# Performance work log

Hardware: AMD Instinct MI355X
Metric: run time of the kernel (lower is better)

The kernel has to match this reference:

```python
"""Hybrid chunk-causal streaming-encoder block (1 layer) with parallel gated token mixers.

Inputs:
  x : (BATCH, SEQ, D_MODEL) float32 residual stream
  p : (DEPTH, BATCH, SEQ, 256) float32 per-layer input embeddings
  plus per-layer parameters stacked along a leading DEPTH axis and a final norm gain.
Output: (BATCH, SEQ, D_MODEL) float32.

Per layer:
  h = RMSNorm(x)
  one combined input projection h @ w_in -> [diff q | diff k | diff v | MLA c_q | MLA c_kv | MLA k_rope | gate A | gate B]
  branch A: differential attention (partial rotary on first quarter of head dims, theta 5e5)
  branch B: multi-head latent attention (low-rank q and kv, decoupled shared rotary key)
  each branch projected to D_MODEL, merged by per-channel sigmoid gates, one output projection, residual add
  SwiGLU FFN (pre-RMSNorm), residual add
  per-layer embedding: (p[i] @ w_ple) * sigmoid(RMSNorm(x) @ w_ple_gate + b), residual add
Final RMSNorm.
All attention is chunk-causal: key chunk index <= query chunk index (CHUNK = 64).
"""
import math
import jax, jax.numpy as jnp
from jax import lax
import numpy as np

D_MODEL = 1024
BATCH = 16
SEQ = 2048
DEPTH = 1

CHUNK = 64
Q_BLOCK = 128
NORM_EPS = 1e-6
NEG_INF = -1e30

DIFF_HEAD_DIM = 64
DIFF_HEADS = D_MODEL // (2 * DIFF_HEAD_DIM)
DIFF_V_DIM = 2 * DIFF_HEAD_DIM
DIFF_ROT_DIM = DIFF_HEAD_DIM // 4
ROPE_THETA = 500000.0

MLA_HEADS = 8
MLA_NOPE_DIM = 64
MLA_ROPE_DIM = 32
MLA_V_DIM = 64
MLA_Q_LORA = 3 * D_MODEL // 8
MLA_KV_LORA = D_MODEL // 4
MLA_ROPE_THETA = 10000.0

FFN_HIDDEN = ((8 * D_MODEL + 3 * 256 - 1) // (3 * 256)) * 256

PLE_DIM = 256

IN_SPLITS = (
    2 * DIFF_HEADS * DIFF_HEAD_DIM,
    2 * DIFF_HEADS * DIFF_HEAD_DIM,
    DIFF_HEADS * DIFF_V_DIM,
    MLA_Q_LORA,
    MLA_KV_LORA,
    MLA_ROPE_DIM,
    D_MODEL,
    D_MODEL,
)
IN_COLS = sum(IN_SPLITS)
IN_SPLIT_POINTS = [int(c) for c in np.cumsum(IN_SPLITS)[:-1]]


def rmsnorm(x, g):
    xf = x.astype(jnp.float32)
    y = xf * lax.rsqrt(jnp.mean(xf * xf, axis=-1, keepdims=True) + NORM_EPS)
    return (y * g.astype(jnp.float32)).astype(x.dtype)


def apply_rope(x, rot_dim, theta):
    """Rotary (rotate-half) on the first rot_dim channels of x: (B, S, H, d)."""
    seq = x.shape[1]
    half = rot_dim // 2
    pos = jnp.arange(seq, dtype=jnp.float32)
    inv_freq = theta ** (-(jnp.arange(0, rot_dim, 2, dtype=jnp.float32) / rot_dim))
    ang = pos[:, None] * inv_freq[None, :]
    cos = jnp.cos(ang)[None, :, None, :]
    sin = jnp.sin(ang)[None, :, None, :]
    xr = x[..., :rot_dim].astype(jnp.float32)
    x1, x2 = xr[..., :half], xr[..., half:]
    rot = jnp.concatenate([x1 * cos - x2 * sin, x2 * cos + x1 * sin], axis=-1).astype(x.dtype)
    return jnp.concatenate([rot, x[..., rot_dim:]], axis=-1)


def chunk_mask(q_start, seq):
    """(Q_BLOCK, seq) boolean: key chunk <= query chunk."""
    q_chunk = (q_start + jnp.arange(Q_BLOCK)) // CHUNK
    k_chunk = jnp.arange(seq) // CHUNK
    return k_chunk[None, :] <= q_chunk[:, None]


def masked_softmax(scores, mask):
    s = jnp.where(mask, scores.astype(jnp.float32), NEG_INF)
    return jax.nn.softmax(s, axis=-1)


def blocks_to_seq(o):
    """(NB, B, H, Q_BLOCK, d) -> (B, S, H, d)."""
    nb, b, h, qb, d = o.shape
    return jnp.transpose(o, (1, 0, 3, 2, 4)).reshape(b, nb * qb, h, d)


def diff_attention(q1, q2, k1, k2, v, lam):
    """q*, k*: (B, H, S, d); v: (B, H, S, 2d); lam: scalar. Returns (B, S, H, 2d)."""
    seq = q1.shape[2]
    scale = DIFF_HEAD_DIM ** -0.5

    def block(i):
        s0 = i * Q_BLOCK
        mask = chunk_mask(s0, seq)
        qb1 = lax.dynamic_slice_in_dim(q1, s0, Q_BLOCK, axis=2)
        qb2 = lax.dynamic_slice_in_dim(q2, s0, Q_BLOCK, axis=2)
        a1 = masked_softmax(jnp.einsum('bhqd,bhkd->bhqk', qb1, k1).astype(jnp.float32) * scale, mask)
        a2 = masked_softmax(jnp.einsum('bhqd,bhkd->bhqk', qb2, k2).astype(jnp.float32) * scale, mask)
        w = (a1 - lam * a2).astype(v.dtype)
        return jnp.einsum('bhqk,bhkd->bhqd', w, v)

    return blocks_to_seq(lax.map(block, jnp.arange(seq // Q_BLOCK)))


def mla_attention(q_nope, q_rope, k_nope, k_rope, v):
    """q_nope,k_nope: (B,H,S,dn); q_rope: (B,H,S,dr); k_rope: (B,S,dr) shared; v: (B,H,S,dv)."""
    seq = q_nope.shape[2]
    scale = (MLA_NOPE_DIM + MLA_ROPE_DIM) ** -0.5

    def block(i):
        s0 = i * Q_BLOCK
        mask = chunk_mask(s0, seq)
        qn = lax.dynamic_slice_in_dim(q_nope, s0, Q_BLOCK, axis=2)
        qr = lax.dynamic_slice_in_dim(q_rope, s0, Q_BLOCK, axis=2)
        s = (jnp.einsum('bhqd,bhkd->bhqk', qn, k_nope).astype(jnp.float32)
             + jnp.einsum('bhqr,bkr->bhqk', qr, k_rope).astype(jnp.float32)) * scale
        a = masked_softmax(s, mask).astype(v.dtype)
        return jnp.einsum('bhqk,bhkd->bhqd', a, v)

    return blocks_to_seq(lax.map(block, jnp.arange(seq // Q_BLOCK)))


def setup_inputs(seed: int = 0) -> dict:
    key = jax.random.key(seed)
    ks = jax.random.split(key, 32)
    f32 = jnp.float32

    def nrm(k, shape, scale):
        return jax.random.normal(k, shape, f32) * scale

    def gain(k, shape):
        return 1.0 + 0.05 * jax.random.normal(k, shape, f32)

    L, D = DEPTH, D_MODEL
    return {
        "x": nrm(ks[0], (BATCH, SEQ, D), 1.0),
        "p": nrm(ks[1], (DEPTH, BATCH, SEQ, PLE_DIM), 1.0),
        "attn_norm": gain(ks[2], (L, D)),
        "w_in": nrm(ks[3], (L, D, IN_COLS), D ** -0.5),
        "b_gate": nrm(ks[4], (L, 2, D), 0.1),
        "lam_q1": nrm(ks[5], (L, DIFF_HEAD_DIM), 0.1),
        "lam_k1": nrm(ks[6], (L, DIFF_HEAD_DIM), 0.1),
        "lam_q2": nrm(ks[7], (L, DIFF_HEAD_DIM), 0.1),
        "lam_k2": nrm(ks[8], (L, DIFF_HEAD_DIM), 0.1),
        "diff_subln": gain(ks[9], (L, DIFF_V_DIM)),
        "w_o_diff": nrm(ks[10], (L, DIFF_HEADS * DIFF_V_DIM, D), (DIFF_HEADS * DIFF_V_DIM) ** -0.5),
        "q_norm": gain(ks[11], (L, MLA_Q_LORA)),
        "w_uq": nrm(ks[12], (L, MLA_Q_LORA, MLA_HEADS * (MLA_NOPE_DIM + MLA_ROPE_DIM)), MLA_Q_LORA ** -0.5),
        "kv_norm": gain(ks[13], (L, MLA_KV_LORA)),
        "w_ukv": nrm(ks[14], (L, MLA_KV_LORA, MLA_HEADS * (MLA_NOPE_DIM + MLA_V_DIM)), MLA_KV_LORA ** -0.5),
        "w_o_mla": nrm(ks[15], (L, MLA_HEADS * MLA_V_DIM, D), (MLA_HEADS * MLA_V_DIM) ** -0.5),
        "w_out": nrm(ks[16], (L, D, D), D ** -0.5),
        "ffn_norm": gain(ks[17], (L, D)),
        "w_ffn_gate": nrm(ks[18], (L, D, FFN_HIDDEN), D ** -0.5),
        "w_ffn_up": nrm(ks[19], (L, D, FFN_HIDDEN), D ** -0.5),
        "w_ffn_down": nrm(ks[20], (L, FFN_HIDDEN, D), FFN_HIDDEN ** -0.5),
        "ple_norm": gain(ks[21], (L, D)),
        "w_ple_gate": nrm(ks[22], (L, D, D), D ** -0.5),
        "b_ple_gate": nrm(ks[23], (L, D), 0.1),
        "w_ple": nrm(ks[24], (L, PLE_DIM, D), PLE_DIM ** -0.5),
        "final_norm": gain(ks[25], (D,)),
    }


def reference(x, p, attn_norm, w_in, b_gate, lam_q1, lam_k1, lam_q2, lam_k2, diff_subln,
              w_o_diff, q_norm, w_uq, kv_norm, w_ukv, w_o_mla, w_out, ffn_norm,
              w_ffn_gate, w_ffn_up, w_ffn_down, ple_norm, w_ple_gate, b_ple_gate, w_ple,
              final_norm):
    B, S, _ = x.shape
    for i in range(DEPTH):
        h = rmsnorm(x, attn_norm[i])
        proj = jnp.einsum('bsd,dc->bsc', h, w_in[i])
        dq, dk, dv, cq, ckv, kr, ga, gb = jnp.split(proj, IN_SPLIT_POINTS, axis=-1)

        dq = apply_rope(dq.reshape(B, S, 2 * DIFF_HEADS, DIFF_HEAD_DIM), DIFF_ROT_DIM, ROPE_THETA)
        dk = apply_rope(dk.reshape(B, S, 2 * DIFF_HEADS, DIFF_HEAD_DIM), DIFF_ROT_DIM, ROPE_THETA)
        dq = jnp.transpose(dq.reshape(B, S, DIFF_HEADS, 2, DIFF_HEAD_DIM), (3, 0, 2, 1, 4))
        dk = jnp.transpose(dk.reshape(B, S, DIFF_HEADS, 2, DIFF_HEAD_DIM), (3, 0, 2, 1, 4))
        dv = jnp.transpose(dv.reshape(B, S, DIFF_HEADS, DIFF_V_DIM), (0, 2, 1, 3))
        lam_init = 0.8 - 0.6 * math.exp(-0.3 * i)
        lam = (jnp.exp(jnp.sum(lam_q1[i].astype(jnp.float32) * lam_k1[i].astype(jnp.float32)))
               - jnp.exp(jnp.sum(lam_q2[i].astype(jnp.float32) * lam_k2[i].astype(jnp.float32)))
               + lam_init)
        od = diff_attention(dq[0], dq[1], dk[0], dk[1], dv, lam)
        od = rmsnorm(od, diff_subln[i]) * (1.0 - lam_init)
        out_a = jnp.einsum('bsc,cd->bsd', od.reshape(B, S, DIFF_HEADS * DIFF_V_DIM), w_o_diff[i])

        q = jnp.einsum('bsr,rc->bsc', rmsnorm(cq, q_norm[i]), w_uq[i])
        q = q.reshape(B, S, MLA_HEADS, MLA_NOPE_DIM + MLA_ROPE_DIM)
        q_nope = jnp.transpose(q[..., :MLA_NOPE_DIM], (0, 2, 1, 3))
        q_rope = jnp.transpose(apply_rope(q[..., MLA_NOPE_DIM:], MLA_ROPE_DIM, MLA_ROPE_THETA), (0, 2, 1, 3))
        kv = jnp.einsum('bsr,rc->bsc', rmsnorm(ckv, kv_norm[i]), w_ukv[i])
        kv = kv.reshape(B, S, MLA_HEADS, MLA_NOPE_DIM + MLA_V_DIM)
        k_nope = jnp.transpose(kv[..., :MLA_NOPE_DIM], (0, 2, 1, 3))
        v_mla = jnp.transpose(kv[..., MLA_NOPE_DIM:], (0, 2, 1, 3))
        k_rope = apply_rope(kr[:, :, None, :], MLA_ROPE_DIM, MLA_ROPE_THETA)[:, :, 0, :]
        om = mla_attention(q_nope, q_rope, k_nope, k_rope, v_mla)
        out_b = jnp.einsum('bsc,cd->bsd', om.reshape(B, S, MLA_HEADS * MLA_V_DIM), w_o_mla[i])

        merged = jax.nn.sigmoid(ga + b_gate[i, 0]) * out_a + jax.nn.sigmoid(gb + b_gate[i, 1]) * out_b
        x = x + jnp.einsum('bsd,de->bse', merged, w_out[i])

        h = rmsnorm(x, ffn_norm[i])
        hid = jax.nn.silu(jnp.einsum('bsd,df->bsf', h, w_ffn_gate[i])) * jnp.einsum('bsd,df->bsf', h, w_ffn_up[i])
        x = x + jnp.einsum('bsf,fd->bsd', hid, w_ffn_down[i])

        h = rmsnorm(x, ple_norm[i])
        gate = jax.nn.sigmoid(jnp.einsum('bsd,de->bse', h, w_ple_gate[i]) + b_ple_gate[i])
        x = x + jnp.einsum('bsp,pd->bsd', p[i], w_ple[i]) * gate

    return rmsnorm(x, final_norm)
```

## Files before the change

### kernel.hip

```cpp
#include <hip/hip_runtime.h>
#include <hip/hip_cooperative_groups.h>
#include <cstdio>
#include <cstdint>
namespace cg = cooperative_groups;

constexpr int M_TOK = 32768, SEQ_LEN = 2048;
constexpr float NEPS = 1e-6f;
constexpr float LOG2E_F = 1.4426950408889634f;
constexpr float QS_D = 0.125f * LOG2E_F;
constexpr float QS_M = 0.10206207261596575f * LOG2E_F;
namespace pg8 {
#define PG8_LAS __attribute__((address_space(3)))
typedef unsigned short bf16_t;
typedef short bf16x8 __attribute__((ext_vector_type(8)));
typedef float f32x4 __attribute__((ext_vector_type(4)));
typedef unsigned u32x4 __attribute__((ext_vector_type(4)));
constexpr int BM = 256, BK = 64, HALF = 128, HTB = HALF * BK * 2  , STAGE_BYTES = 8 * HTB, NXCD = 8, WGM = 8;

__host__ __device__ __forceinline__ int lds_byte(int r, int c) { const int st = (r >> 4) * 2 + (c >> 5), rr = r & 15, cc = c & 31, ob = rr * 64 + cc * 2; return st * 1024 + (ob ^ (((ob >> 9) & 1) << 5)); }
__host__ __device__ __forceinline__ void stage_rc(int b, int& R, int& C) { const int st = b / 1024, sb = b % 1024, swz = sb ^ (((sb >> 9) & 1) << 5); R = (st >> 1) * 16 + swz / 64; C = (st & 1) * 32 + (swz % 64) / 2; }
__host__ __device__ __forceinline__ int perm32(int rho) { const int n = rho >> 4, i = rho & 15; return 8 * (i >> 2) + 4 * n + (i & 3); }

struct Unit { int pm, pn; };
struct Gemm { const bf16_t* A; const bf16_t* Bt; int M, N, K; };

struct StaticOrder {
    int nM, nN, nwg, G, c;
    __host__ __device__ void init(int M, int N, int G_, int c_) { nM = M / BM; nN = N / BM; nwg = nM * nN; G = G_; c = c_; }
    __host__ __device__ bool next(int i, Unit& u) const {
        const long L = (long)i * G + c; if (L >= nwg) return false;
        int wgid = (int)L; { const int q = nwg / NXCD, r = nwg % NXCD, xcd = wgid % NXCD, off = wgid / NXCD; wgid = (xcd < r ? xcd * (q + 1) : r * (q + 1) + (xcd - r) * q) + off; }
        const int nig = WGM * nN, gid = wgid / nig, fm = gid * WGM, gsz = (nM - fm) < WGM ? (nM - fm) : WGM;
        u.pm = fm + ((wgid % nig) % gsz); u.pn = (wgid % nig) / gsz; return true;
    }
    __device__ __forceinline__ void a_ready(const Unit&) const {}
    __device__ __forceinline__ void done(const Unit&) const {}
};

typedef unsigned u32x4 __attribute__((ext_vector_type(4)));
typedef unsigned u32x2 __attribute__((ext_vector_type(2)));
typedef float f32x2 __attribute__((ext_vector_type(2)));
typedef __bf16 bf16x2_t __attribute__((ext_vector_type(2)));
__device__ __forceinline__ unsigned pk2(float lo, float hi) { f32x2 v = {lo, hi}; bf16x2_t b = __builtin_convertvector(v, bf16x2_t); return __builtin_bit_cast(unsigned, b); }
__device__ __forceinline__ void st8(bf16_t* p, f32x4 a, f32x4 b) { u32x4 w; w.x = pk2(a[0], a[1]); w.y = pk2(a[2], a[3]); w.z = pk2(b[0], b[1]); w.w = pk2(b[2], b[3]); *(u32x4*)p = w; }
__device__ __forceinline__ void st8nt(bf16_t* p, f32x4 a, f32x4 b) { u32x4 w; w.x = pk2(a[0], a[1]); w.y = pk2(a[2], a[3]); w.z = pk2(b[0], b[1]); w.w = pk2(b[2], b[3]); __builtin_nontemporal_store(w, (u32x4*)p); }
__device__ __forceinline__ void ld8(const bf16_t* p, f32x4& a, f32x4& b) { const u32x4 w = *(const u32x4*)p;
    a[0] = __uint_as_float(w.x << 16); a[1] = __uint_as_float(w.x & 0xffff0000u); a[2] = __uint_as_float(w.y << 16); a[3] = __uint_as_float(w.y & 0xffff0000u);
    b[0] = __uint_as_float(w.z << 16); b[1] = __uint_as_float(w.z & 0xffff0000u); b[2] = __uint_as_float(w.w << 16); b[3] = __uint_as_float(w.w & 0xffff0000u); }
__device__ __forceinline__ void up8(const u32x4 w, f32x4& a, f32x4& b) {
    a[0] = __uint_as_float(w.x << 16); a[1] = __uint_as_float(w.x & 0xffff0000u); a[2] = __uint_as_float(w.y << 16); a[3] = __uint_as_float(w.y & 0xffff0000u);
    b[0] = __uint_as_float(w.z << 16); b[1] = __uint_as_float(w.z & 0xffff0000u); b[2] = __uint_as_float(w.w << 16); b[3] = __uint_as_float(w.w & 0xffff0000u); }
__device__ __forceinline__ float sigm(float x) { return __builtin_amdgcn_rcpf(1.f + __expf(-x)); }
__device__ __forceinline__ f32x4 sigm4(f32x4 x) { f32x4 o; o[0] = sigm(x[0]); o[1] = sigm(x[1]); o[2] = sigm(x[2]); o[3] = sigm(x[3]); return o; }
__device__ __forceinline__ float quad_sum(float s) { s += __shfl_xor(s, 16); s += __shfl_xor(s, 32); return s; }
__device__ __forceinline__ float sq4(f32x4 v) { return (v[0] * v[0] + v[1] * v[1]) + (v[2] * v[2] + v[3] * v[3]); }
__device__ __forceinline__ f32x4 rope4(f32x4 v, f32x4 t) { f32x4 o; o[0] = v[0] * t[0] - v[1] * t[1]; o[1] = v[1] * t[0] + v[0] * t[1]; o[2] = v[2] * t[2] - v[3] * t[3]; o[3] = v[3] * t[2] + v[2] * t[3]; return o; }
#define EPI_FENCE() asm volatile("" ::: "memory")
#define EPI_LOOP_AM _Pragma("unroll") for (int ai = 0; ai < 2; ++ai) _Pragma("unroll") for (int m = 0; m < 4; ++m)

struct EpiInProj {
    static constexpr bool PERM = true, AFTER_DRAIN = false, HAS_MID = false;
    bf16_t *QD, *KD, *VD, *SA, *SB, *CKV, *CQ, *KR; float *SSQ, *SSKV; const float* bgate; const float* tabD; const float* tabM;
    __device__ __forceinline__ void operator()(const f32x4 (&acc)[2][2][4][2], const Unit& u, int wr, int wc, int fr, int fq) const {
        const int pn = u.pn, rbase = u.pm * BM + wr * 64 + fr, lc = wc * 32 + fq * 8;
        if (pn < 8) {
            bf16_t* dst = (pn < 4 ? QD : KD) + (pn & 3) * 256 + lc; const float sc = pn < 4 ? QS_D : 1.f;
            const bool rp = ((wc & 1) == 0) && (fq < 2);
            EPI_LOOP_AM { const int row = rbase + ai * HALF + m * 16; f32x4 t0 = {1.f, 0.f, 1.f, 0.f}, t1 = t0;
                if (rp) { const f32x4* tp = (const f32x4*)(tabD + ((size_t)(row & (SEQ_LEN - 1)) * 8 + 4 * fq) * 2); t0 = tp[0]; t1 = tp[1]; }
#pragma unroll
                for (int bj = 0; bj < 2; ++bj) st8(dst + (size_t)row * 1024 + bj * HALF, rope4(acc[ai][bj][m][0], t0) * sc, rope4(acc[ai][bj][m][1], t1) * sc);
                EPI_FENCE(); }
        } else if (pn < 12) {
            bf16_t* dst = VD + (pn - 8) * 256 + lc;
            EPI_LOOP_AM { const int row = rbase + ai * HALF + m * 16;
#pragma unroll
                for (int bj = 0; bj < 2; ++bj) st8(dst + (size_t)row * 1024 + bj * HALF, acc[ai][bj][m][0], acc[ai][bj][m][1]); }
        } else if (pn < 20) {
            const int t = (pn - 12) & 3; bf16_t* dst = (pn < 16 ? SA : SB) + t * 256 + lc; const float* bp = bgate + (pn < 16 ? 0 : 1024) + t * 256 + lc;
            f32x4 b[2][2];
#pragma unroll
            for (int bj = 0; bj < 2; ++bj) { b[bj][0] = *(const f32x4*)(bp + bj * HALF); b[bj][1] = *(const f32x4*)(bp + bj * HALF + 4); }
            EPI_LOOP_AM { const int row = rbase + ai * HALF + m * 16;
#pragma unroll
                for (int bj = 0; bj < 2; ++bj) st8nt(dst + (size_t)row * 1024 + bj * HALF, sigm4(acc[ai][bj][m][0] + b[bj][0]), sigm4(acc[ai][bj][m][1] + b[bj][1])); }
        } else if (pn == 20) {
            EPI_LOOP_AM { const int row = rbase + ai * HALF + m * 16; float s = 0.f;
#pragma unroll
                for (int bj = 0; bj < 2; ++bj) { st8(CKV + (size_t)row * 256 + bj * HALF + lc, acc[ai][bj][m][0], acc[ai][bj][m][1]); s += sq4(acc[ai][bj][m][0]) + sq4(acc[ai][bj][m][1]); }
                s = quad_sum(s); if (fq == 0) SSKV[(size_t)row * 4 + wc] = s; }
        } else if (pn == 21) {
            EPI_LOOP_AM { const int row = rbase + ai * HALF + m * 16; float s = 0.f;
#pragma unroll
                for (int bj = 0; bj < 2; ++bj) { st8(CQ + (size_t)row * 384 + bj * HALF + lc, acc[ai][bj][m][0], acc[ai][bj][m][1]); s += sq4(acc[ai][bj][m][0]) + sq4(acc[ai][bj][m][1]); }
                s = quad_sum(s); if (fq == 0) SSQ[(size_t)row * 8 + wc] = s; }
        } else {
            EPI_LOOP_AM { const int row = rbase + ai * HALF + m * 16;
                st8(CQ + (size_t)row * 384 + 256 + lc, acc[ai][0][m][0], acc[ai][0][m][1]);
                float s = sq4(acc[ai][0][m][0]) + sq4(acc[ai][0][m][1]); s = quad_sum(s); if (fq == 0) SSQ[(size_t)row * 8 + 4 + wc] = s;
                if (wc == 0) { const f32x4* tp = (const f32x4*)(tabM + ((size_t)(row & (SEQ_LEN - 1)) * 16 + 4 * fq) * 2);
                    st8(KR + (size_t)row * 32 + fq * 8, rope4(acc[ai][1][m][0], tp[0]), rope4(acc[ai][1][m][1], tp[1])); }
                EPI_FENCE(); }
        }
    }
};
struct EpiQUp {
    static constexpr bool PERM = true, AFTER_DRAIN = false, HAS_MID = false;
    const float* SSQ; const float* tabM; bf16_t* QM;
    __device__ __forceinline__ void operator()(const f32x4 (&acc)[2][2][4][2], const Unit& u, int wr, int wc, int fr, int fq) const {
        const int rbase = u.pm * BM + wr * 64 + fr, c0 = u.pn * BM + wc * 32 + fq * 8;
        const int hl0 = c0 % 96, hl1 = (c0 + HALF) % 96;
        EPI_LOOP_AM { const int row = rbase + ai * HALF + m * 16;
            const f32x4 s0 = *(const f32x4*)(SSQ + (size_t)row * 8), s1 = *(const f32x4*)(SSQ + (size_t)row * 8 + 4);
            const float rstd = __builtin_amdgcn_rsqf(((s0[0] + s0[1]) + (s0[2] + s0[3]) + (s1[0] + s1[1]) + (s1[2] + s1[3])) * (1.f / 384.f) + NEPS) * QS_M;
            const float* tb = tabM + (size_t)(row & (SEQ_LEN - 1)) * 32;
#pragma unroll
            for (int bj = 0; bj < 2; ++bj) { const int hl = bj ? hl1 : hl0; const bool rp = hl >= 64; const f32x4 id = {1.f, 0.f, 1.f, 0.f};
                const f32x4* tp = (const f32x4*)(tb + (rp ? hl - 64 : 0)); const f32x4 t0 = rp ? tp[0] : id, t1 = rp ? tp[1] : id;
                st8(QM + (size_t)row * 768 + c0 + bj * HALF, rope4(acc[ai][bj][m][0] * rstd, t0), rope4(acc[ai][bj][m][1] * rstd, t1)); EPI_FENCE(); }
            }
    }
};
struct EpiKVUp {
    static constexpr bool PERM = true, AFTER_DRAIN = false, HAS_MID = false;
    const float* SSKV; bf16_t* KVM;
    __device__ __forceinline__ void operator()(const f32x4 (&acc)[2][2][4][2], const Unit& u, int wr, int wc, int fr, int fq) const {
        const int rbase = u.pm * BM + wr * 64 + fr, c0 = u.pn * BM + wc * 32 + fq * 8;
        EPI_LOOP_AM { const int row = rbase + ai * HALF + m * 16;
            const f32x4 s0 = *(const f32x4*)(SSKV + (size_t)row * 4);
            const float rstd = __builtin_amdgcn_rsqf(((s0[0] + s0[1]) + (s0[2] + s0[3])) * (1.f / 256.f) + NEPS);
#pragma unroll
            for (int bj = 0; bj < 2; ++bj) st8(KVM + (size_t)row * 1024 + c0 + bj * HALF, acc[ai][bj][m][0] * rstd, acc[ai][bj][m][1] * rstd);
            EPI_FENCE(); }
    }
};
struct EpiMerge {
    static constexpr bool PERM = true, AFTER_DRAIN = false, HAS_MID = true; static constexpr int MID_T = 16;
    const bf16_t* SA; const bf16_t* SB; bf16_t* MG;
    __device__ __forceinline__ void mid(f32x4 (&acc)[2][2][4][2], const Unit& u, int wr, int wc, int fr, int fq) const {
        int rbase = u.pm * BM + wr * 64 + fr; const int c0 = u.pn * BM + wc * 32 + fq * 8;
        asm volatile("" : "+v"(rbase));
#pragma unroll
        for (int ai = 0; ai < 2; ++ai)
#pragma unroll
            for (int m = 0; m < 4; ++m) { u32x4 ga[2], gb[2];
#pragma unroll
                for (int bj = 0; bj < 2; ++bj) { const size_t o = (size_t)(rbase + ai * HALF + m * 16) * 1024 + c0 + bj * HALF;
                    ga[bj] = __builtin_nontemporal_load((const u32x4*)(SA + o)); gb[bj] = *(const u32x4*)(SB + o); }
                EPI_FENCE();
#pragma unroll
                for (int bj = 0; bj < 2; ++bj) { f32x4 a0, a1, b0, b1; up8(ga[bj], a0, a1); up8(gb[bj], b0, b1);
#pragma unroll
                    for (int e = 0; e < 4; ++e) { acc[ai][bj][m][0][e] *= a0[e] * __builtin_amdgcn_rcpf(b0[e]); acc[ai][bj][m][1][e] *= a1[e] * __builtin_amdgcn_rcpf(b1[e]); } }
                EPI_FENCE(); }
    }
    __device__ __forceinline__ void operator()(const f32x4 (&acc)[2][2][4][2], const Unit& u, int wr, int wc, int fr, int fq) const {
        const int rbase = u.pm * BM + wr * 64 + fr, c0 = u.pn * BM + wc * 32 + fq * 8;
#pragma unroll
        for (int ai = 0; ai < 2; ++ai) { u32x4 g[4][2];
#pragma unroll
            for (int m = 0; m < 4; ++m)
#pragma unroll
                for (int bj = 0; bj < 2; ++bj) g[m][bj] = __builtin_nontemporal_load((const u32x4*)(SB + (size_t)(rbase + ai * HALF + m * 16) * 1024 + c0 + bj * HALF));
            EPI_FENCE();
#pragma unroll
            for (int m = 0; m < 4; ++m)
#pragma unroll
                for (int bj = 0; bj < 2; ++bj) { f32x4 g0, g1; up8(g[m][bj], g0, g1); st8(MG + (size_t)(rbase + ai * HALF + m * 16) * 1024 + c0 + bj * HALF, acc[ai][bj][m][0] * g0, acc[ai][bj][m][1] * g1); }
            EPI_FENCE(); }
    }
};
template <bool RES_BF16> struct EpiResid {
    static constexpr bool PERM = true, AFTER_DRAIN = false, HAS_MID = false;
    const void* res; bf16_t* xb; float* SS;
    __device__ __forceinline__ void operator()(const f32x4 (&acc)[2][2][4][2], const Unit& u, int wr, int wc, int fr, int fq) const {
        const int rbase = u.pm * BM + wr * 64 + fr, c0 = u.pn * BM + wc * 32 + fq * 8;
        if constexpr (RES_BF16) {
#pragma unroll
            for (int ai = 0; ai < 2; ++ai) { u32x4 r[4][2];
#pragma unroll
                for (int m = 0; m < 4; ++m)
#pragma unroll
                    for (int bj = 0; bj < 2; ++bj) r[m][bj] = *(const u32x4*)((const bf16_t*)res + (size_t)(rbase + ai * HALF + m * 16) * 1024 + c0 + bj * HALF);
                EPI_FENCE();
#pragma unroll
                for (int m = 0; m < 4; ++m) { const int row = rbase + ai * HALF + m * 16; float s = 0.f;
#pragma unroll
                    for (int bj = 0; bj < 2; ++bj) { f32x4 r0, r1; up8(r[m][bj], r0, r1); const f32x4 v0 = r0 + acc[ai][bj][m][0], v1 = r1 + acc[ai][bj][m][1];
                        st8(xb + (size_t)row * 1024 + c0 + bj * HALF, v0, v1); s += sq4(v0) + sq4(v1); }
                    s = quad_sum(s); if (fq == 0) SS[(size_t)row * 16 + u.pn * 4 + wc] = s; }
                EPI_FENCE(); }
        } else {
#pragma unroll
            for (int ai = 0; ai < 2; ++ai)
#pragma unroll
                for (int mp = 0; mp < 2; ++mp) { f32x4 r[2][2][2];
#pragma unroll
                    for (int mm = 0; mm < 2; ++mm)
#pragma unroll
                        for (int bj = 0; bj < 2; ++bj) { const float* p = (const float*)res + (size_t)(rbase + ai * HALF + (2 * mp + mm) * 16) * 1024 + c0 + bj * HALF; r[mm][bj][0] = __builtin_nontemporal_load((const f32x4*)p); r[mm][bj][1] = __builtin_nontemporal_load((const f32x4*)(p + 4)); }
                    EPI_FENCE();
#pragma unroll
                    for (int mm = 0; mm < 2; ++mm) { const int m = 2 * mp + mm, row = rbase + ai * HALF + m * 16; float s = 0.f;
#pragma unroll
                        for (int bj = 0; bj < 2; ++bj) { const f32x4 v0 = r[mm][bj][0] + acc[ai][bj][m][0], v1 = r[mm][bj][1] + acc[ai][bj][m][1];
                            st8(xb + (size_t)row * 1024 + c0 + bj * HALF, v0, v1); s += sq4(v0) + sq4(v1); }
                        s = quad_sum(s); if (fq == 0) SS[(size_t)row * 16 + u.pn * 4 + wc] = s; }
                    EPI_FENCE(); }
        }
    }
};
__device__ __forceinline__ float rstd16(const float* ss) { const f32x4 a = *(const f32x4*)ss, b = *(const f32x4*)(ss + 4), c = *(const f32x4*)(ss + 8), d = *(const f32x4*)(ss + 12);
    const f32x4 t = (a + b) + (c + d); return __builtin_amdgcn_rsqf(((t[0] + t[1]) + (t[2] + t[3])) * (1.f / 1024.f) + NEPS); }
struct EpiSwiGLU {
    static constexpr bool PERM = true, AFTER_DRAIN = false, HAS_MID = false;
    const float* SS; bf16_t* HID;
    __device__ __forceinline__ void operator()(const f32x4 (&acc)[2][2][4][2], const Unit& u, int wr, int wc, int fr, int fq) const {
        const int rbase = u.pm * BM + wr * 64 + fr, c0 = u.pn * HALF + wc * 32 + fq * 8;
        EPI_LOOP_AM { const int row = rbase + ai * HALF + m * 16; const float rstd = rstd16(SS + (size_t)row * 16);
            const f32x4 g0 = acc[ai][0][m][0] * rstd, g1 = acc[ai][0][m][1] * rstd, u0 = acc[ai][1][m][0] * rstd, u1 = acc[ai][1][m][1] * rstd;
            st8(HID + (size_t)row * 2816 + c0, g0 * sigm4(g0) * u0, g1 * sigm4(g1) * u1);
            EPI_FENCE(); }
    }
};
struct EpiPleA {
    static constexpr bool PERM = true, AFTER_DRAIN = false, HAS_MID = false;
    bf16_t* T;
    __device__ __forceinline__ void operator()(const f32x4 (&acc)[2][2][4][2], const Unit& u, int wr, int wc, int fr, int fq) const {
        const int rbase = u.pm * BM + wr * 64 + fr, c0 = u.pn * BM + wc * 32 + fq * 8;
        EPI_LOOP_AM { const int row = rbase + ai * HALF + m * 16;
#pragma unroll
            for (int bj = 0; bj < 2; ++bj) st8(T + (size_t)row * 1024 + c0 + bj * HALF, acc[ai][bj][m][0], acc[ai][bj][m][1]); }
    }
};
struct EpiPleB {
    static constexpr bool PERM = true, AFTER_DRAIN = false, HAS_MID = false;
    const float* SS2; const float* bias; const bf16_t* X2; const bf16_t* T2; bf16_t* X3; float* SS3;
    __device__ __forceinline__ void operator()(const f32x4 (&acc)[2][2][4][2], const Unit& u, int wr, int wc, int fr, int fq) const {
        const int rbase = u.pm * BM + wr * 64 + fr, c0 = u.pn * BM + wc * 32 + fq * 8;
#pragma unroll
        for (int ai = 0; ai < 2; ++ai)
#pragma unroll
          for (int mp = 0; mp < 2; ++mp) { u32x4 x[2][2], t[2][2]; float rs[2];
#pragma unroll
            for (int mm = 0; mm < 2; ++mm) { const int row = rbase + ai * HALF + (2 * mp + mm) * 16;
#pragma unroll
                for (int bj = 0; bj < 2; ++bj) { const size_t o = (size_t)row * 1024 + c0 + bj * HALF; x[mm][bj] = *(const u32x4*)(X2 + o); t[mm][bj] = *(const u32x4*)(T2 + o); }
                rs[mm] = rstd16(SS2 + (size_t)row * 16); }
            EPI_FENCE();
#pragma unroll
            for (int mm = 0; mm < 2; ++mm) { const int m = 2 * mp + mm, row = rbase + ai * HALF + m * 16; float s = 0.f;
#pragma unroll
                for (int bj = 0; bj < 2; ++bj) { const f32x4 b0 = *(const f32x4*)(bias + c0 + bj * HALF), b1 = *(const f32x4*)(bias + c0 + bj * HALF + 4);
                    f32x4 x0, x1, t0, t1; up8(x[mm][bj], x0, x1); up8(t[mm][bj], t0, t1);
                    const f32x4 v0 = x0 + t0 * sigm4(acc[ai][bj][m][0] * rs[mm] + b0), v1 = x1 + t1 * sigm4(acc[ai][bj][m][1] * rs[mm] + b1);
                    st8(X3 + (size_t)row * 1024 + c0 + bj * HALF, v0, v1); s += sq4(v0) + sq4(v1); }
                s = quad_sum(s); if (fq == 0) SS3[(size_t)row * 16 + u.pn * 4 + wc] = s; }
            EPI_FENCE(); }
    }
};
template <class Epi, class Sched, bool ALIGN_EPI = false, bool SP2 = false>
__device__ __forceinline__ void gemm_phase(PG8_LAS unsigned char* lds, const Gemm g, const Sched& S, const Epi& E) {
    int tid_ = threadIdx.x; asm volatile("" : "+v"(tid_)); const int tid = tid_, wid = __builtin_amdgcn_readfirstlane(tid >> 6), lane = tid & 63, wr = wid >> 2, wc = wid & 3, fr = lane & 15, fq = lane >> 4;
    const int K = g.K, nt = K / BK;
    unsigned voffA[2], voffB[2];
#pragma unroll
    for (int i = 0; i < 2; ++i) { int R, C; stage_rc(tid * 16 + i * 8192, R, C); const int Rb = Epi::PERM ? ((R & ~31) + perm32(R & 31)) : R;
        voffA[i] = (unsigned)(R * K + C) * 2u; voffB[i] = (unsigned)(Rb * K + C) * 2u; }
    const size_t kstep = (size_t)(BK * 2);
    const size_t hstep = (size_t)HALF * K * 2;
    const size_t tstep = 2 * hstep;
    const unsigned ldsw = (unsigned)wid * 1024u;
    const int aoff = lds_byte(wr * 64 + fr, fq * 8), boff = lds_byte(wc * 32 + fr, fq * 8);
#define PG8_SA(b, h) (((b) * 2 + (h)) * HTB)
#define PG8_SB(b, h) ((4 + (b) * 2 + (h)) * HTB)
#define PG8_STAGE(bufoff, gbase, voff) do { _Pragma("unroll") for (int _i = 0; _i < 2; ++_i) \
        __builtin_amdgcn_global_load_lds((const unsigned*)((const char*)(gbase) + (voff)[_i]), (PG8_LAS unsigned*)(lds + (bufoff) + ldsw + _i * 8192), 16, 0, 0); } while (0)
#define PG8_LDA(dst, b, h) do { _Pragma("unroll") for (int m = 0; m < 4; ++m) _Pragma("unroll") for (int k = 0; k < 2; ++k) dst[m][k] = *(const PG8_LAS bf16x8*)(lds + PG8_SA(b, h) + aoff + m * 2048 + k * 1024); } while (0)
#define PG8_LDB(dst, b, h) do { _Pragma("unroll") for (int n = 0; n < 2; ++n) _Pragma("unroll") for (int k = 0; k < 2; ++k) dst[n][k] = *(const PG8_LAS bf16x8*)(lds + PG8_SB(b, h) + boff + n * 2048 + k * 1024); } while (0)
#define PG8_MMA(ai, bj, At, Bt) do { __builtin_amdgcn_s_setprio(1); _Pragma("unroll") for (int m = 0; m < 4; ++m) _Pragma("unroll") for (int n = 0; n < 2; ++n) _Pragma("unroll") for (int k = 0; k < 2; ++k) \
        acc[ai][bj][m][n] = __builtin_amdgcn_mfma_f32_16x16x32_bf16(Bt[n][k], At[m][k], acc[ai][bj][m][n], 0, 0, 0); __builtin_amdgcn_s_setprio(0); } while (0)
#define PG8_WAIT_V(n) asm volatile("s_waitcnt vmcnt(" #n ")" ::: "memory")
#define PG8_WAIT_L(n) asm volatile("s_waitcnt lgkmcnt(" #n ")" ::: "memory")
#define PG8_BAR __builtin_amdgcn_s_barrier()
#define PG8_SCHED __builtin_amdgcn_sched_barrier(0)
    Unit cur, nxt; int ui = 0;
    if (!S.next(0, cur)) return;
    f32x4 acc[2][2][4][2];
#pragma unroll
    for (int a = 0; a < 2; ++a)
#pragma unroll
        for (int b = 0; b < 2; ++b)
#pragma unroll
            for (int m = 0; m < 4; ++m)
#pragma unroll
                for (int n = 0; n < 2; ++n) acc[a][b][m][n] = (f32x4){0.f, 0.f, 0.f, 0.f};
    bf16x8 At[4][2], B0[2][2], B1[2][2];
    const char* cA = (const char*)g.A + (size_t)cur.pm * tstep; const char* cB = (const char*)g.Bt + (size_t)cur.pn * tstep;
    S.a_ready(cur);
    if constexpr (SP2) {
        PG8_STAGE(PG8_SB(0, 0), cB, voffB); PG8_STAGE(PG8_SB(0, 1), cB + hstep, voffB); PG8_STAGE(PG8_SA(0, 0), cA, voffA); PG8_STAGE(PG8_SA(0, 1), cA + hstep, voffA);
        if (wr == 1) PG8_BAR;
        PG8_WAIT_V(2); PG8_BAR;
        PG8_STAGE(PG8_SB(1, 0), cB + kstep, voffB); PG8_STAGE(PG8_SA(1, 0), cA + kstep, voffA); PG8_STAGE(PG8_SB(1, 1), cB + hstep + kstep, voffB);
        PG8_WAIT_V(6); PG8_BAR;
    } else {
        PG8_STAGE(PG8_SB(0, 0), cB, voffB); PG8_STAGE(PG8_SA(0, 0), cA, voffA); PG8_STAGE(PG8_SB(0, 1), cB + hstep, voffB); PG8_STAGE(PG8_SA(0, 1), cA + hstep, voffA);
        if (wr == 1) PG8_BAR;
        PG8_WAIT_V(4); PG8_BAR;
        PG8_STAGE(PG8_SB(1, 0), cB + kstep, voffB); PG8_STAGE(PG8_SA(1, 0), cA + kstep, voffA); PG8_STAGE(PG8_SB(1, 1), cB + hstep + kstep, voffB);
        PG8_WAIT_V(6); PG8_BAR;
    }
    for (;;) {
        const bool has_next = S.next(ui + 1, nxt);
        const char* nA = has_next ? (const char*)g.A + (size_t)nxt.pm * tstep : cA; const char* nB = has_next ? (const char*)g.Bt + (size_t)nxt.pn * tstep : cB;
        for (int t = 0; t < nt; t += 2) {
            if constexpr (Epi::HAS_MID) { if (t == Epi::MID_T) { __builtin_amdgcn_sched_barrier(0); E.mid(acc, cur, wr, wc, fr, fq); __builtin_amdgcn_sched_barrier(0); } }
            const bool last = (t == nt - 2);
            const char* a1 = cA + (size_t)(t + 1) * kstep;
            const char* a2 = last ? nA : cA + (size_t)(t + 2) * kstep; const char* b2 = last ? nB : cB + (size_t)(t + 2) * kstep;
            const char* a3 = a2 + kstep; const char* b3 = b2 + kstep;
            if (last && has_next) S.a_ready(nxt);
            if constexpr (SP2) {
            PG8_LDB(B0, 0, 0); PG8_LDB(B1, 0, 1); PG8_SCHED; PG8_LDA(At, 0, 0); PG8_STAGE(PG8_SA(1, 1), a1 + hstep, voffA);
            PG8_WAIT_V(8); PG8_WAIT_L(0); PG8_BAR; PG8_MMA(0, 0, At, B0); PG8_MMA(0, 1, At, B1); PG8_BAR; PG8_SCHED;
            PG8_LDA(At, 0, 1); PG8_STAGE(PG8_SB(0, 0), b2, voffB); PG8_STAGE(PG8_SB(0, 1), b2 + hstep, voffB); PG8_STAGE(PG8_SA(0, 0), a2, voffA);
            PG8_WAIT_V(8); PG8_WAIT_L(0); PG8_BAR; PG8_MMA(1, 0, At, B0); PG8_MMA(1, 1, At, B1); PG8_BAR; PG8_SCHED;
            PG8_LDB(B0, 1, 0); PG8_LDB(B1, 1, 1); PG8_SCHED; PG8_LDA(At, 1, 0); PG8_STAGE(PG8_SA(0, 1), a2 + hstep, voffA);
            PG8_WAIT_V(8); PG8_WAIT_L(0); PG8_BAR; PG8_MMA(0, 0, At, B0); PG8_MMA(0, 1, At, B1); PG8_BAR; PG8_SCHED;
            PG8_LDA(At, 1, 1); PG8_STAGE(PG8_SB(1, 0), b3, voffB); PG8_STAGE(PG8_SB(1, 1), b3 + hstep, voffB); PG8_STAGE(PG8_SA(1, 0), a3, voffA);
            PG8_WAIT_V(8); PG8_WAIT_L(0); PG8_BAR; PG8_MMA(1, 0, At, B0); PG8_MMA(1, 1, At, B1); PG8_BAR; PG8_SCHED;
            } else {
            PG8_LDB(B0, 0, 0); PG8_SCHED; PG8_LDA(At, 0, 0); PG8_STAGE(PG8_SA(1, 1), a1 + hstep, voffA);
            PG8_WAIT_L(8); PG8_BAR; PG8_WAIT_L(0); PG8_MMA(0, 0, At, B0); PG8_BAR; PG8_SCHED;
            PG8_LDB(B1, 0, 1); PG8_STAGE(PG8_SB(0, 0), b2, voffB);
            PG8_BAR; PG8_WAIT_L(0); PG8_MMA(0, 1, At, B1); PG8_BAR;
            PG8_LDA(At, 0, 1); PG8_STAGE(PG8_SA(0, 0), a2, voffA);
            PG8_BAR; PG8_WAIT_L(0); PG8_MMA(1, 0, At, B0); PG8_BAR; PG8_SCHED;
            PG8_STAGE(PG8_SB(0, 1), b2 + hstep, voffB);
            PG8_WAIT_V(6); PG8_BAR; PG8_MMA(1, 1, At, B1); PG8_BAR;
            PG8_LDB(B0, 1, 0); PG8_SCHED; PG8_LDA(At, 1, 0); PG8_STAGE(PG8_SA(0, 1), a2 + hstep, voffA);
            PG8_WAIT_L(8); PG8_BAR; PG8_WAIT_L(0); PG8_MMA(0, 0, At, B0); PG8_BAR; PG8_SCHED;
            PG8_LDB(B1, 1, 1); PG8_STAGE(PG8_SB(1, 0), b3, voffB);
            PG8_BAR; PG8_WAIT_L(0); PG8_MMA(0, 1, At, B1); PG8_BAR;
            PG8_LDA(At, 1, 1); PG8_STAGE(PG8_SA(1, 0), a3, voffA);
            PG8_BAR; PG8_WAIT_L(0); PG8_MMA(1, 0, At, B0); PG8_BAR; PG8_SCHED;
            PG8_STAGE(PG8_SB(1, 1), b3 + hstep, voffB);
            PG8_WAIT_V(6); PG8_BAR; PG8_MMA(1, 1, At, B1); PG8_BAR;
            }
        }
        if constexpr (ALIGN_EPI) { if (wr == 0) PG8_BAR; }
        if constexpr (!Epi::AFTER_DRAIN) { E(acc, cur, wr, wc, fr, fq); S.done(cur); }
        if (!has_next) break;
#pragma unroll
        for (int a = 0; a < 2; ++a)
#pragma unroll
            for (int b = 0; b < 2; ++b)
#pragma unroll
                for (int m = 0; m < 4; ++m)
#pragma unroll
                    for (int n = 0; n < 2; ++n) acc[a][b][m][n] = (f32x4){0.f, 0.f, 0.f, 0.f};
        cur = nxt; cA = nA; cB = nB; ++ui;
        if constexpr (ALIGN_EPI) { if (wr == 1) PG8_BAR; }
    }
    PG8_WAIT_V(0);
    if constexpr (!ALIGN_EPI) { if (wr == 0) PG8_BAR; }
    PG8_BAR;
    if constexpr (Epi::AFTER_DRAIN) { E.fused(acc, cur, wr, wc, fr, fq, lds, wid, lane); S.done(cur); }
#undef PG8_SA
#undef PG8_SB
#undef PG8_STAGE
#undef PG8_LDA
#undef PG8_LDB
#undef PG8_MMA
#undef PG8_WAIT_V
#undef PG8_WAIT_L
#undef PG8_BAR
#undef PG8_SCHED
}
}
namespace att {
#define ATT_LAS __attribute__((address_space(3)))
typedef unsigned short bf16_t;
typedef short bf16x8 __attribute__((ext_vector_type(8)));
typedef short s16x4 __attribute__((ext_vector_type(4)));
typedef float f32x16 __attribute__((ext_vector_type(16)));
typedef float f32x4 __attribute__((ext_vector_type(4)));
typedef unsigned u32x4 __attribute__((ext_vector_type(4)));
typedef unsigned u32x2 __attribute__((ext_vector_type(2)));
constexpr int KB0 = 0, KBSZ = 12288, VB0 = 24576, VBSZ = 16384;
__device__ __forceinline__ float swap_max(float m) { auto rr = __builtin_amdgcn_permlane32_swap(__float_as_uint(m), __float_as_uint(m), false, false); return fmaxf(__uint_as_float(rr[0]), __uint_as_float(rr[1])); }
__device__ __forceinline__ float swap_sum(float m) { auto rr = __builtin_amdgcn_permlane32_swap(__float_as_uint(m), __float_as_uint(m), false, false); return __uint_as_float(rr[0]) + __uint_as_float(rr[1]); }
__device__ __forceinline__ s16x4 vtr(const ATT_LAS char* p) { return __builtin_bit_cast(s16x4, __builtin_amdgcn_ds_read_tr16_b64_v4i16((ATT_LAS s16x4*)p)); }
__device__ __forceinline__ float max3f(float a, float b, float c) { float r; asm("v_max3_f32 %0, %1, %2, %3" : "=v"(r) : "v"(a), "v"(b), "v"(c)); return r; }
__device__ __forceinline__ int crow(int r, int hi) { return (r & 3) + 8 * (r >> 2) + 4 * hi; }

template <int DQK, int DV, bool MLA>
__device__ __forceinline__ void attn_pass(ATT_LAS char* lds, const bf16_t* qp, const bf16_t* kg, const bf16_t* krg, const bf16_t* vg, int NT, int myNT, f32x16 (&o)[DV / 32], float& linv) {
    int tid_ = threadIdx.x; asm volatile("" : "+v"(tid_)); const int tid = tid_, lane = tid & 63, wid = __builtin_amdgcn_readfirstlane(tid >> 6), r32 = lane & 31, hi = lane >> 5;
    bf16x8 qr[DQK / 16];
#pragma unroll
    for (int d0 = 0; d0 < DQK / 16; ++d0) qr[d0] = *(const bf16x8*)(qp + d0 * 16);
    const bf16_t* ksrc = kg + (size_t)lane * 1024 + wid * 8;
    const bf16_t* krsrc = krg + (size_t)lane * 32 + (wid & 3) * 8;
    const bf16_t* vsrc = vg + (size_t)(16 * (wid & 3) + (lane >> 2)) * 1024 + (wid >> 2) * 32 + (lane & 3) * 8;
    const int sto = wid * 1024 + lane * 16;
    u32x4 kr0 = {0u, 0u, 0u, 0u}, kr1 = kr0, vr0 = kr0, vr1 = kr0;
#define ATT_LOAD(t) do { kr0 = *(const u32x4*)(ksrc + (size_t)(t) * 65536); if (MLA) { if (wid < 4) kr1 = *(const u32x4*)(krsrc + (size_t)(t) * 2048); } \
        vr0 = *(const u32x4*)(vsrc + (size_t)(t) * 65536); if (DV == 128) vr1 = *(const u32x4*)(vsrc + (size_t)(t) * 65536 + 64); } while (0)
#define ATT_STORE(b) do { *(ATT_LAS u32x4*)(lds + KB0 + (b) * KBSZ + sto) = kr0; if (MLA) { if (wid < 4) *(ATT_LAS u32x4*)(lds + KB0 + (b) * KBSZ + 8192 + sto) = kr1; } \
        *(ATT_LAS u32x4*)(lds + VB0 + (b) * VBSZ + sto) = vr0; if (DV == 128) *(ATT_LAS u32x4*)(lds + VB0 + (b) * VBSZ + 8192 + sto) = vr1; } while (0)
#pragma unroll
    for (int i = 0; i < DV / 32; ++i)
#pragma unroll
        for (int r = 0; r < 16; ++r) o[i][r] = 0.f;
    float mref = 0.f, lsum = 0.f;
    ATT_LOAD(0); ATT_STORE(0); __syncthreads();
    for (int t = 0; t < NT; ++t) {
        const int b = t & 1;
        if (t + 1 < NT) ATT_LOAD(t + 1);
        if (t < myNT) {
            const ATT_LAS char* kp = lds + KB0 + b * KBSZ + hi * 1024 + r32 * 16;
            f32x16 p0, p1;
#pragma unroll
            for (int r = 0; r < 16; ++r) { p0[r] = -mref; p1[r] = -mref; }
#pragma unroll
            for (int d0 = 0; d0 < DQK / 16; ++d0) {
                const bf16x8 k0 = *(const ATT_LAS bf16x8*)(kp + d0 * 2048), k1 = *(const ATT_LAS bf16x8*)(kp + d0 * 2048 + 512);
                p0 = __builtin_amdgcn_mfma_f32_32x32x16_bf16(k0, qr[d0], p0, 0, 0, 0);
                p1 = __builtin_amdgcn_mfma_f32_32x32x16_bf16(k1, qr[d0], p1, 0, 0, 0);
            }
            asm volatile("s_nop 15\n\ts_nop 7" : "+v"(p0), "+v"(p1));
            float mxa = max3f(p0[0], p0[1], p1[0]), mxb = max3f(p0[2], p0[3], p1[1]); mxa = max3f(mxa, p1[2], p1[3]);
#pragma unroll
            for (int r = 4; r < 16; r += 4) { mxa = max3f(mxa, p0[r], p0[r + 1]); mxb = max3f(mxb, p0[r + 2], p0[r + 3]); mxa = max3f(mxa, p1[r], p1[r + 1]); mxb = max3f(mxb, p1[r + 2], p1[r + 3]); }
            float mx = swap_max(max3f(mxa, mxb, mxb));
            if (__any(mx > 8.f)) {
                const float dl = fmaxf(mx, 0.f), al = __builtin_amdgcn_exp2f(-dl);
                lsum *= al;
#pragma unroll
                for (int i = 0; i < DV / 32; ++i)
#pragma unroll
                    for (int r = 0; r < 16; ++r) o[i][r] *= al;
#pragma unroll
                for (int r = 0; r < 16; ++r) { p0[r] -= dl; p1[r] -= dl; }
                mref += dl;
            }
            float ls = 0.f;
#pragma unroll
            for (int r = 0; r < 16; ++r) { p0[r] = __builtin_amdgcn_exp2f(p0[r]); p1[r] = __builtin_amdgcn_exp2f(p1[r]); ls += p0[r] + p1[r]; }
            lsum += ls;
            u32x4 pw[4];
#pragma unroll
            for (int j = 0; j < 4; ++j) { pw[0][j] = pg8::pk2(p0[2 * j], p0[2 * j + 1]); pw[1][j] = pg8::pk2(p0[8 + 2 * j], p0[9 + 2 * j]); pw[2][j] = pg8::pk2(p1[2 * j], p1[2 * j + 1]); pw[3][j] = pg8::pk2(p1[8 + 2 * j], p1[9 + 2 * j]); }
            const ATT_LAS char* vp = lds + VB0 + b * VBSZ + ((lane >> 4) & 1) * 32 + (lane & 3) * 8 + (4 * hi + ((lane & 15) >> 2)) * 64;
#pragma unroll
            for (int i = 0; i < DV / 32; ++i)
#pragma unroll
                for (int ks = 0; ks < 4; ++ks) {
                    const s16x4 lo = vtr(vp + i * 4096 + ks * 1024), hh = vtr(vp + i * 4096 + ks * 1024 + 512);
                    const bf16x8 vf = {lo[0], lo[1], lo[2], lo[3], hh[0], hh[1], hh[2], hh[3]};
                    o[i] = __builtin_amdgcn_mfma_f32_32x32x16_bf16(vf, __builtin_bit_cast(bf16x8, pw[ks]), o[i], 0, 0, 0);
                }
        }
        if (t + 1 < NT) ATT_STORE(b ^ 1);
        __syncthreads();
    }
    linv = __builtin_amdgcn_rcpf(swap_sum(lsum));
#undef ATT_LOAD
#undef ATT_STORE
}

__device__ __forceinline__ void qk_softmax64(const ATT_LAS char* kbuf, const ATT_LAS char* qimg, float& mref, float& lsum, f32x16 (&o)[4], u32x4 (&pw)[4], int r32, int hi) {
    const ATT_LAS char* kp = kbuf + hi * 1024 + r32 * 16;
    f32x16 p0, p1;
#pragma unroll
    for (int r = 0; r < 16; ++r) { p0[r] = -mref; p1[r] = -mref; }
#pragma unroll
    for (int d0 = 0; d0 < 4; ++d0) {
        const bf16x8 k0 = *(const ATT_LAS bf16x8*)(kp + d0 * 2048), k1 = *(const ATT_LAS bf16x8*)(kp + d0 * 2048 + 512), q = *(const ATT_LAS bf16x8*)(qimg + d0 * 1024);
        p0 = __builtin_amdgcn_mfma_f32_32x32x16_bf16(k0, q, p0, 0, 0, 0);
        p1 = __builtin_amdgcn_mfma_f32_32x32x16_bf16(k1, q, p1, 0, 0, 0);
    }
    asm volatile("s_nop 15\n\ts_nop 7" : "+v"(p0), "+v"(p1));
    float mxa = max3f(p0[0], p0[1], p1[0]), mxb = max3f(p0[2], p0[3], p1[1]); mxa = max3f(mxa, p1[2], p1[3]);
#pragma unroll
    for (int r = 4; r < 16; r += 4) { mxa = max3f(mxa, p0[r], p0[r + 1]); mxb = max3f(mxb, p0[r + 2], p0[r + 3]); mxa = max3f(mxa, p1[r], p1[r + 1]); mxb = max3f(mxb, p1[r + 2], p1[r + 3]); }
    const float mx = swap_max(max3f(mxa, mxb, mxb));
    if (__any(mx > 8.f)) {
        const float dl = fmaxf(mx, 0.f), al = __builtin_amdgcn_exp2f(-dl);
        lsum *= al;
#pragma unroll
        for (int i = 0; i < 4; ++i)
#pragma unroll
            for (int r = 0; r < 16; ++r) o[i][r] *= al;
#pragma unroll
        for (int r = 0; r < 16; ++r) { p0[r] -= dl; p1[r] -= dl; }
        mref += dl;
    }
    float ls = 0.f;
#pragma unroll
    for (int r = 0; r < 16; ++r) { p0[r] = __builtin_amdgcn_exp2f(p0[r]); p1[r] = __builtin_amdgcn_exp2f(p1[r]); ls += p0[r] + p1[r]; }
    lsum += ls;
#pragma unroll
    for (int j = 0; j < 4; ++j) { pw[0][j] = pg8::pk2(p0[2 * j], p0[2 * j + 1]); pw[1][j] = pg8::pk2(p0[8 + 2 * j], p0[9 + 2 * j]); pw[2][j] = pg8::pk2(p1[2 * j], p1[2 * j + 1]); pw[3][j] = pg8::pk2(p1[8 + 2 * j], p1[9 + 2 * j]); }
}
__device__ __forceinline__ void diff_unit(ATT_LAS char* lds, int b, int h, int qb, const bf16_t* QD, const bf16_t* KD, const bf16_t* VD, bf16_t* OD, const float* subln, float lam) {
    int tid_ = threadIdx.x; asm volatile("" : "+v"(tid_)); const int tid = tid_, lane = tid & 63, wid = __builtin_amdgcn_readfirstlane(tid >> 6), r32 = lane & 31, hi = lane >> 5;
    const size_t row0 = (size_t)b * SEQ_LEN, qrow = row0 + qb * 256 + wid * 32 + r32;
    const int NT = 4 * qb + 4, myNT = 4 * qb + (wid >> 1) + 1;
    constexpr int DKB0 = 0, DKBSZ = 16384, DVB0 = 32768, DVBSZ = 16384;
    ATT_LAS char* qimg = lds + 65536 + wid * 8192 + hi * 512 + r32 * 16;
    { const bf16_t* qp = QD + qrow * 1024 + (2 * h) * 64 + hi * 8;
#pragma unroll
      for (int d0 = 0; d0 < 4; ++d0) { *(ATT_LAS bf16x8*)(qimg + d0 * 1024) = *(const bf16x8*)(qp + d0 * 16); *(ATT_LAS bf16x8*)(qimg + 4096 + d0 * 1024) = *(const bf16x8*)(qp + 64 + d0 * 16); } }
    const bf16_t* ksrc = KD + row0 * 1024 + (2 * h) * 64 + (size_t)lane * 1024 + wid * 8;
    const bf16_t* vsrc = VD + row0 * 1024 + h * 128 + (size_t)(16 * (wid & 3) + (lane >> 2)) * 1024 + (wid >> 2) * 32 + (lane & 3) * 8;
    const int sto = wid * 1024 + lane * 16;
    const int vlane = ((lane >> 4) & 1) * 32 + (lane & 3) * 8 + (4 * hi + ((lane & 15) >> 2)) * 64;
    u32x4 ka, kb, va, vb;
#define DF_LOAD(t) do { ka = *(const u32x4*)(ksrc + (size_t)(t) * 65536); kb = *(const u32x4*)(ksrc + (size_t)(t) * 65536 + 64); va = *(const u32x4*)(vsrc + (size_t)(t) * 65536); vb = *(const u32x4*)(vsrc + (size_t)(t) * 65536 + 64); } while (0)
#define DF_STORE(bf) do { *(ATT_LAS u32x4*)(lds + DKB0 + (bf) * DKBSZ + sto) = ka; *(ATT_LAS u32x4*)(lds + DKB0 + (bf) * DKBSZ + 8192 + sto) = kb; \
        *(ATT_LAS u32x4*)(lds + DVB0 + (bf) * DVBSZ + sto) = va; *(ATT_LAS u32x4*)(lds + DVB0 + (bf) * DVBSZ + 8192 + sto) = vb; } while (0)
    f32x16 o1[4], o2[4];
#pragma unroll
    for (int i = 0; i < 4; ++i)
#pragma unroll
        for (int r = 0; r < 16; ++r) { o1[i][r] = 0.f; o2[i][r] = 0.f; }
    float m1 = 0.f, l1 = 0.f, m2 = 0.f, l2 = 0.f;
    DF_LOAD(0); DF_STORE(0); __syncthreads();
    for (int t = 0; t < NT; ++t) {
        const int bf = t & 1;
        if (t + 1 < NT) DF_LOAD(t + 1);
        if (t < myNT) {
            u32x4 pwa[4], pwb[4];
            qk_softmax64(lds + DKB0 + bf * DKBSZ, qimg, m1, l1, o1, pwa, r32, hi);
            qk_softmax64(lds + DKB0 + bf * DKBSZ + 8192, qimg + 4096, m2, l2, o2, pwb, r32, hi);
            const ATT_LAS char* vp = lds + DVB0 + bf * DVBSZ + vlane;
#pragma unroll
            for (int i = 0; i < 4; ++i)
#pragma unroll
                for (int ks = 0; ks < 4; ++ks) {
                    const s16x4 lo = vtr(vp + i * 4096 + ks * 1024), hh = vtr(vp + i * 4096 + ks * 1024 + 512);
                    const bf16x8 vf = {lo[0], lo[1], lo[2], lo[3], hh[0], hh[1], hh[2], hh[3]};
                    o1[i] = __builtin_amdgcn_mfma_f32_32x32x16_bf16(vf, __builtin_bit_cast(bf16x8, pwa[ks]), o1[i], 0, 0, 0);
                    o2[i] = __builtin_amdgcn_mfma_f32_32x32x16_bf16(vf, __builtin_bit_cast(bf16x8, pwb[ks]), o2[i], 0, 0, 0);
                }
        }
        if (t + 1 < NT) DF_STORE(bf ^ 1);
        __syncthreads();
    }
#undef DF_LOAD
#undef DF_STORE
    const float li1 = __builtin_amdgcn_rcpf(swap_sum(l1)), c2 = lam * __builtin_amdgcn_rcpf(swap_sum(l2)); float ss = 0.f;
#pragma unroll
    for (int i = 0; i < 4; ++i)
#pragma unroll
        for (int r = 0; r < 16; ++r) { const float v = o1[i][r] * li1 - o2[i][r] * c2; o1[i][r] = v; ss += v * v; }
    ss = swap_sum(ss);
    const float rstd = __builtin_amdgcn_rsqf(ss * (1.f / 128.f) + NEPS) * 0.8f;
    bf16_t* op = OD + qrow * 1536 + h * 128 + 4 * hi;
#pragma unroll
    for (int i = 0; i < 4; ++i)
#pragma unroll
        for (int rq = 0; rq < 4; ++rq) { const int dv = 32 * i + 8 * rq; const f32x4 g = *(const f32x4*)(subln + dv + 4 * hi);
            u32x2 w; w.x = pg8::pk2(o1[i][4 * rq] * rstd * g[0], o1[i][4 * rq + 1] * rstd * g[1]); w.y = pg8::pk2(o1[i][4 * rq + 2] * rstd * g[2], o1[i][4 * rq + 3] * rstd * g[3]);
            *(u32x2*)(op + dv) = w; }
}
__device__ __forceinline__ void mla_unit(ATT_LAS char* lds, int b, int h, int qb, const bf16_t* QM, const bf16_t* KVM, const bf16_t* KR, bf16_t* OM) {
    int tid_ = threadIdx.x; asm volatile("" : "+v"(tid_)); const int tid = tid_, lane = tid & 63, wid = __builtin_amdgcn_readfirstlane(tid >> 6), r32 = lane & 31, hi = lane >> 5;
    const size_t row0 = (size_t)b * SEQ_LEN, qrow = row0 + qb * 256 + wid * 32 + r32;
    const int NT = 4 * qb + 4, myNT = 4 * qb + (wid >> 1) + 1;
    f32x16 o[2]; float li;
    attn_pass<96, 64, true>(lds, QM + qrow * 768 + h * 96 + hi * 8, KVM + row0 * 1024 + h * 128, KR + row0 * 32, KVM + row0 * 1024 + h * 128 + 64, NT, myNT, o, li);
    bf16_t* op = OM + qrow * 1536 + 1024 + h * 64 + 4 * hi;
#pragma unroll
    for (int i = 0; i < 2; ++i)
#pragma unroll
        for (int rq = 0; rq < 4; ++rq) { const int dv = 32 * i + 8 * rq;
            u32x2 w; w.x = pg8::pk2(o[i][4 * rq] * li, o[i][4 * rq + 1] * li); w.y = pg8::pk2(o[i][4 * rq + 2] * li, o[i][4 * rq + 3] * li);
            *(u32x2*)(op + dv) = w; }
}
}
#define LAS __attribute__((address_space(3)))
typedef unsigned short bf16;
typedef float f32x4 __attribute__((ext_vector_type(4)));
typedef unsigned v4u __attribute__((ext_vector_type(4)));
typedef unsigned v2u __attribute__((ext_vector_type(2)));
constexpr int NWAVES = 8, LDS_BYTES = 147456;
constexpr size_t MiB = 1ull << 20;
constexpr size_t WS_TABD = 0, WS_TABM = 128 * 1024, WS_LAM = 384 * 1024, WS_BAR = 512 * 1024;
constexpr size_t WS_SSQ = 1 * MiB, WS_SSKV = 2 * MiB, WS_SS1 = 3 * MiB, WS_SS2 = 5 * MiB, WS_SS3 = 7 * MiB;
constexpr size_t WS_WIN = 10 * MiB, WS_WGU = WS_WIN + 5888ull * 1024 * 2, WS_WDN = WS_WGU + 5632ull * 1024 * 2, WS_WOD = WS_WDN + 1024ull * 2816 * 2, WS_WOUT = WS_WOD + 2 * MiB,
                 WS_WPG = WS_WOUT + 2 * MiB, WS_WOM = WS_WPG + 2 * MiB, WS_WUQ = WS_WOM + 1 * MiB, WS_WUKV = WS_WUQ + 768ull * 384 * 2, WS_WPLE = WS_WUKV + 1024ull * 256 * 2, WS_WEND = WS_WPLE + 1024ull * 256 * 2;
static_assert(WS_WEND <= 47 * MiB, "weights");
constexpr size_t WS_PB = 47 * MiB;
constexpr size_t WS_XN = 64 * MiB, WS_QM = 64 * MiB, WS_X1B = 64 * MiB;
constexpr size_t WS_QD = 128 * MiB, WS_KD = 192 * MiB, WS_VD = 256 * MiB, WS_KVM = 320 * MiB;
constexpr size_t WS_T = 192 * MiB, WS_MG = 320 * MiB;
constexpr size_t WS_HID = 128 * MiB, WS_X2B = 304 * MiB;
constexpr size_t WS_X3B = 384 * MiB, WS_T2B = 448 * MiB;
constexpr size_t WS_CKV = 384 * MiB, WS_CQ = 400 * MiB, WS_ODM = 384 * MiB, WS_KR = 480 * MiB, WS_WCAT = 482 * MiB;
constexpr size_t WS_END = 512 * MiB;

#define XB_TMO      128
#define XB_XCNT(j)  (256  + 64 * (j))
#define XB_XSUB(j)  (1280 + 64 * (j))
#define XB_XGEN(j)  (2304 + 64 * (j))
#define XB_TOP      3328
#define XB_TOPGEN   3392
#define XCD_BAR_WORDS 3456
#define XB_SPIN_CAP (1u << 18)

__device__ __forceinline__ unsigned xb_ld(unsigned* p)              { return __hip_atomic_load(p, __ATOMIC_RELAXED, __HIP_MEMORY_SCOPE_AGENT); }
__device__ __forceinline__ unsigned xb_add(unsigned* p, unsigned v) { return __hip_atomic_fetch_add(p, v, __ATOMIC_RELAXED, __HIP_MEMORY_SCOPE_AGENT); }
__device__ __forceinline__ unsigned xb_xcc_id() { return (unsigned)__builtin_amdgcn_s_getreg((3 << 11) | 20) & 0xFu; }
#define XB_SPIN(cond, bar) do { unsigned _sp = 0; while (cond) { __builtin_amdgcn_s_sleep(1); \
    if ((++_sp & 255u) == 0u) { if (xb_ld(&(bar)[XB_TMO])) break; if (_sp > XB_SPIN_CAP) { atomicAdd(&(bar)[XB_TMO], 1u); break; } } } } while (0)

struct XcdBarrier {
    unsigned* bar; unsigned x;
    volatile LAS unsigned* st;
};

__device__ __forceinline__ XcdBarrier xcd_barrier_post(unsigned* bar, volatile LAS unsigned* st) {
    XcdBarrier b; b.bar = bar; b.x = xb_xcc_id(); b.st = st;
    if (threadIdx.x == 0) (void)xb_add(&bar[XB_XCNT(b.x)], 1u);
    return b;
}
__device__ __forceinline__ void xcd_barrier_complete(unsigned* bar, unsigned x, unsigned& nloc, unsigned& nx) {
    const unsigned G = gridDim.x * gridDim.y * gridDim.z;
    unsigned sum, cnt, mine, sp = 0u;
    for (;;) {
        sum = 0u; cnt = 0u; mine = 0u;
#pragma unroll
        for (unsigned j = 0; j < 16; ++j) { const unsigned c = xb_ld(&bar[XB_XCNT(j)]); sum += c; cnt += (c > 0u) ? 1u : 0u; mine = (j == x) ? c : mine; }
        if (sum == G) break;
        __builtin_amdgcn_s_sleep(1);
        if ((++sp & 255u) == 0u) { if (xb_ld(&bar[XB_TMO])) break; if (sp > XB_SPIN_CAP) { atomicAdd(&bar[XB_TMO], 1u); break; } }
    }
    nloc = mine > 0u ? mine : 1u; nx = cnt > 0u ? cnt : 1u;
}

__device__ __forceinline__ void xcd_barrier(const XcdBarrier& b) {
    asm volatile("s_waitcnt vmcnt(0)" ::: "memory");
    __syncthreads();
    if (threadIdx.x == 0) {
        unsigned* bar = b.bar;
        __builtin_amdgcn_s_waitcnt(0);
        unsigned nloc = b.st[0], nx = b.st[1];
        if (nloc == 0u) { xcd_barrier_complete(bar, b.x, nloc, nx); b.st[0] = nloc; b.st[1] = nx; }
        const unsigned old = xb_add(&bar[XB_XSUB(b.x)], 1u);
        const unsigned gen = old / nloc;
        if (old + 1u == (gen + 1u) * nloc) {
            __builtin_amdgcn_fence(__ATOMIC_RELEASE, "agent");
            asm volatile("s_waitcnt vmcnt(0)" ::: "memory");
            const unsigned og = xb_add(&bar[XB_TOP], 1u);
            const unsigned tg = og / nx;
            if (og + 1u == (tg + 1u) * nx) xb_add(&bar[XB_TOPGEN], 1u);
            else XB_SPIN(xb_ld(&bar[XB_TOPGEN]) == tg, bar);
            __builtin_amdgcn_fence(__ATOMIC_ACQUIRE, "agent");
            xb_add(&bar[XB_XGEN(b.x)], 1u);
            asm volatile("s_waitcnt vmcnt(0)" ::: "memory");
        } else {
            XB_SPIN(xb_ld(&bar[XB_XGEN(b.x)]) == gen, bar);
            __builtin_amdgcn_fence(__ATOMIC_ACQUIRE, "agent");
            asm volatile("s_waitcnt vmcnt(0)" ::: "memory");
        }
    }
    __syncthreads();
}

struct Args {
    const float *x, *p, *attn_norm, *w_in, *b_gate, *lam_q1, *lam_k1, *lam_q2, *lam_k2, *diff_subln, *w_o_diff, *q_norm, *w_uq, *kv_norm, *w_ukv, *w_o_mla, *w_out, *ffn_norm,
        *w_ffn_gate, *w_ffn_up, *w_ffn_down, *ple_norm, *w_ple_gate, *b_ple_gate, *w_ple, *final_norm;
    float* out; unsigned char* ws;
};

__device__ __forceinline__ float wave_sum(float v) {
#pragma unroll
    for (int o = 1; o < 64; o <<= 1) v += __shfl_xor(v, o);
    return v;
}
__device__ __forceinline__ void wprep_item(int kind, const float* W, const float* W2, int ld, int K, int Nout, const float* gain, bf16* WT, int item, LAS float* scr, int lane) {
    const int nnb = Nout / 32, kb = item / nnb, nb = item % nnb, k0 = kb * 64, n0 = nb * 32, nl = lane & 31, ks = lane >> 5, n = n0 + nl;
    const float* base = W; int col = n;
    if (kind == 1) {
        if (n < 2048) { const int hl = n & 63; col = (n & ~63) + (hl < 16 ? ((hl & 1) ? (hl >> 1) + 8 : (hl >> 1)) : hl); }
        else if (n < 3072) col = n;
        else if (n < 5120) col = 3744 + (n - 3072);
        else if (n < 5376) col = 3456 + (n - 5120);
        else if (n < 5760) col = 3072 + (n - 5376);
        else if (n < 5792) { const int hl = n - 5760; col = 3712 + ((hl & 1) ? (hl >> 1) + 16 : (hl >> 1)); }
        else col = -1;
    } else if (kind == 2) { const int h = n / 96, hl = n % 96; int s = hl; if (hl >= 64) { const int r = hl - 64; s = 64 + ((r & 1) ? (r >> 1) + 16 : (r >> 1)); } col = h * 96 + s;
    } else if (kind == 3) { const int pn = n >> 8, r = n & 255; if (r < 128) col = pn * 128 + r; else { base = W2; col = pn * 128 + (r - 128); } }
    const float* src = base + (size_t)(k0 + ks) * ld + (col >= 0 ? col : 0);
    float v[32];
#pragma unroll
    for (int i = 0; i < 32; ++i) v[i] = __builtin_nontemporal_load(src + (size_t)(2 * i) * ld);
    if (col < 0) {
#pragma unroll
        for (int i = 0; i < 32; ++i) v[i] = 0.f;
    }
    if (gain) { const float* gp = gain + k0 + ks;
#pragma unroll
        for (int i = 0; i < 32; ++i) v[i] *= gp[2 * i]; }
#pragma unroll
    for (int i = 0; i < 32; ++i) scr[(2 * i + ks) * 33 + nl] = v[i];
    asm volatile("s_waitcnt lgkmcnt(0)" ::: "memory");
    const int c = lane & 7;
#pragma unroll
    for (int j = 0; j < 4; ++j) { const int nn = (lane >> 3) + 8 * j; const LAS float* s = scr + (8 * c) * 33 + nn;
        v4u o; o.x = pg8::pk2(s[0], s[33]); o.y = pg8::pk2(s[2 * 33], s[3 * 33]); o.z = pg8::pk2(s[4 * 33], s[5 * 33]); o.w = pg8::pk2(s[6 * 33], s[7 * 33]);
        *(v4u*)(WT + (size_t)(n0 + nn) * K + k0 + 8 * c) = o; }
    asm volatile("s_waitcnt lgkmcnt(0)" ::: "memory");
}

#define WSP(T, off) ((T*)(a.ws + (off)))
#define tabD WSP(float, WS_TABD)
#define tabM WSP(float, WS_TABM)
#define lamp WSP(float, WS_LAM)
#define SSQ WSP(float, WS_SSQ)
#define SSKV WSP(float, WS_SSKV)
#define SS1 WSP(float, WS_SS1)
#define SS2 WSP(float, WS_SS2)
#define SS3 WSP(float, WS_SS3)
#define Win WSP(bf16, WS_WIN)
#define Wgu WSP(bf16, WS_WGU)
#define Wdn WSP(bf16, WS_WDN)
#define Wod WSP(bf16, WS_WOD)
#define Wout WSP(bf16, WS_WOUT)
#define Wpg WSP(bf16, WS_WPG)
#define Wom WSP(bf16, WS_WOM)
#define Wuq WSP(bf16, WS_WUQ)
#define Wukv WSP(bf16, WS_WUKV)
#define Wple WSP(bf16, WS_WPLE)
#define PB WSP(bf16, WS_PB)
#define XN WSP(bf16, WS_XN)
#define QM WSP(bf16, WS_QM)
#define X1B WSP(bf16, WS_X1B)
#define QD WSP(bf16, WS_QD)
#define KD WSP(bf16, WS_KD)
#define VD WSP(bf16, WS_VD)
#define KVM WSP(bf16, WS_KVM)
#define MG WSP(bf16, WS_MG)
#define HID WSP(bf16, WS_HID)
#define X2B WSP(bf16, WS_X2B)
#define CKV WSP(bf16, WS_CKV)
#define CQ WSP(bf16, WS_CQ)
#define KR WSP(bf16, WS_KR)
#define ODM WSP(bf16, WS_ODM)
#define Wcat WSP(bf16, WS_WCAT)
#define TBUF WSP(bf16, WS_T)
#define X3B WSP(bf16, WS_X3B)
#define T2B WSP(bf16, WS_T2B)
#define SA ((bf16*)a.out)
#define SB ((bf16*)a.out + (size_t)M_TOK * 1024)
template <class E> __device__ __forceinline__ void run_gemm(LAS unsigned char* lds, const bf16* A, const bf16* Bt, int N, int K, const E& e) {
    asm volatile("" : "+s"(K));
    pg8::Gemm g{A, Bt, M_TOK, N, K}; pg8::StaticOrder S; S.init(M_TOK, N, (int)gridDim.x, (int)blockIdx.x);
    pg8::gemm_phase<E, pg8::StaticOrder, true, true>(lds, g, S, e);
}

__global__ void __launch_bounds__(NWAVES * 64, 2) fwd_megakernel(Args a) {
    extern __shared__ __attribute__((aligned(16))) unsigned char lds_raw[];
    cg::grid_group grid = cg::this_grid();
    LAS unsigned char* lds = (LAS unsigned char*)lds_raw;
    int tid0_ = threadIdx.x; asm volatile("" : "+v"(tid0_)); const int tid = tid0_, lane = tid & 63, wave = __builtin_amdgcn_readfirstlane(tid >> 6);
    const int G = gridDim.x, gw = blockIdx.x * NWAVES + wave, NGW = G * NWAVES;
    volatile LAS unsigned* bst = (volatile LAS unsigned*)(lds + (LDS_BYTES - 64));
    if (tid < 2) bst[tid] = 0u;
    __syncthreads();
    const XcdBarrier xbar = xcd_barrier_post((unsigned*)(a.ws + WS_BAR), bst);
#if !defined(SKIP_P0)
    {
        LAS float* scr = (LAS float*)(lds + wave * 8448);
        constexpr int I0 = 16 * 184, I1 = I0 + 16 * 176, I2 = I1 + 44 * 32, I3 = I2 + 512, I4 = I3 + 512, I5 = I4 + 512, I6 = I5 + 256, I7 = I6 + 144, I8 = I7 + 128, I9 = I8 + 128;
        for (int it = gw; it < I9; it += NGW) {
            if (it < I0)      wprep_item(1, a.w_in, nullptr, 5792, 1024, 5888, nullptr, Win, it, scr, lane);
            else if (it < I1) wprep_item(3, a.w_ffn_gate, a.w_ffn_up, 2816, 1024, 5632, a.ffn_norm, Wgu, it - I0, scr, lane);
            else if (it < I2) wprep_item(0, a.w_ffn_down, nullptr, 1024, 2816, 1024, nullptr, Wdn, it - I1, scr, lane);
            else if (it < I3) wprep_item(0, a.w_o_diff, nullptr, 1024, 1536, 1024, nullptr, Wcat, it - I2, scr, lane);
            else if (it < I4) wprep_item(0, a.w_out, nullptr, 1024, 1024, 1024, nullptr, Wout, it - I3, scr, lane);
            else if (it < I5) wprep_item(0, a.w_ple_gate, nullptr, 1024, 1024, 1024, a.ple_norm, Wpg, it - I4, scr, lane);
            else if (it < I6) wprep_item(0, a.w_o_mla, nullptr, 1024, 1536, 1024, nullptr, Wcat + 1024, it - I5, scr, lane);
            else if (it < I7) wprep_item(2, a.w_uq, nullptr, 768, 384, 768, a.q_norm, Wuq, it - I6, scr, lane);
            else if (it < I8) wprep_item(0, a.w_ukv, nullptr, 1024, 256, 1024, a.kv_norm, Wukv, it - I7, scr, lane);
            else              wprep_item(0, a.w_ple, nullptr, 1024, 256, 1024, nullptr, Wple, it - I8, scr, lane);
        }
        for (int r0 = gw * 4; r0 < M_TOK; r0 += NGW * 4) {
            f32x4 v[4][4]; float s[4];
#pragma unroll
            for (int q = 0; q < 4; ++q) { const f32x4* xr = (const f32x4*)(a.x + (size_t)(r0 + q) * 1024) + lane; s[q] = 0.f;
#pragma unroll
                for (int j = 0; j < 4; ++j) v[q][j] = __builtin_nontemporal_load(xr + 64 * j); }
            f32x4 pq[4];
#pragma unroll
            for (int q = 0; q < 4; ++q) pq[q] = __builtin_nontemporal_load((const f32x4*)(a.p + (size_t)(r0 + q) * 256) + lane);
#pragma unroll
            for (int q = 0; q < 4; ++q) {
#pragma unroll
                for (int j = 0; j < 4; ++j) s[q] += pg8::sq4(v[q][j]);
                const float rstd = __builtin_amdgcn_rsqf(wave_sum(s[q]) * (1.f / 1024.f) + NEPS);
                v2u* o8 = (v2u*)(XN + (size_t)(r0 + q) * 1024) + lane;
#pragma unroll
                for (int j = 0; j < 4; ++j) { const f32x4 g = ((const f32x4*)a.attn_norm)[lane + 64 * j]; const f32x4 y = v[q][j] * rstd * g; v2u w; w.x = pg8::pk2(y[0], y[1]); w.y = pg8::pk2(y[2], y[3]); o8[64 * j] = w; }
                v2u wp; wp.x = pg8::pk2(pq[q][0], pq[q][1]); wp.y = pg8::pk2(pq[q][2], pq[q][3]); ((v2u*)(PB + (size_t)(r0 + q) * 256))[lane] = wp; }
        }
        { const int gt = blockIdx.x * 512 + tid, GT = G * 512;
          for (int i = gt; i < 2048 * 24; i += GT) {
              const int pos = i / 24, f = i % 24; const bool dm = f < 8; const int fi = dm ? f : f - 8;
              const float invf = dm ? __builtin_amdgcn_exp2f(-18.931568569324174f * (float)fi * 0.125f) : __builtin_amdgcn_exp2f(-13.287712379549449f * (float)fi * 0.0625f);
              const float ang = (float)pos * invf; const double rev = (double)ang * 0.15915494309189535; const float fr = (float)(rev - floor(rev));
              const float cs = __builtin_amdgcn_cosf(fr), sn = __builtin_amdgcn_sinf(fr);
              float* dst = dm ? tabD + ((size_t)pos * 8 + fi) * 2 : tabM + ((size_t)pos * 16 + fi) * 2; dst[0] = cs; dst[1] = sn;
          }
          if (blockIdx.x == 0 && wave == 0) { const float s1 = wave_sum(a.lam_q1[lane] * a.lam_k1[lane]), s2 = wave_sum(a.lam_q2[lane] * a.lam_k2[lane]); if (lane == 0) lamp[0] = __expf(s1) - __expf(s2) + 0.2f; }
        }
    }
    xcd_barrier(xbar);
    if (a.ws == nullptr) grid.sync();
    #endif

#if !defined(SKIP_P1)
    { pg8::EpiInProj e{QD, KD, VD, SA, SB, CKV, CQ, KR, SSQ, SSKV, a.b_gate, tabD, tabM}; run_gemm(lds, XN, Win, 5888, 1024, e); }
    xcd_barrier(xbar);
    #endif

#if !defined(SKIP_P2)
    { pg8::EpiQUp e{SSQ, tabM, QM}; run_gemm(lds, CQ, Wuq, 768, 384, e); }
    { pg8::EpiKVUp e{SSKV, KVM}; run_gemm(lds, CKV, Wukv, 1024, 256, e); }
    xcd_barrier(xbar);
    #endif

#if !defined(SKIP_P3)
    {
        const float lam = lamp[0];
        for (int i = blockIdx.x; i < 2048; i += G) {
            const int type = i >> 10, rem = i & 1023, j = rem >> 8, half = (rem >> 7) & 1, bh = rem & 127;
            const int qb = half ? (j == 0 ? 6 : j == 1 ? 4 : j == 2 ? 3 : 1) : (j == 0 ? 7 : j == 1 ? 5 : j == 2 ? 2 : 0);
            if (type == 0) att::diff_unit((ATT_LAS char*)lds, bh >> 3, bh & 7, qb, QD, KD, VD, ODM, a.diff_subln, lam);
            else           att::mla_unit((ATT_LAS char*)lds, bh >> 3, bh & 7, qb, QM, KVM, KR, ODM);
        }
    }
    xcd_barrier(xbar);
    #endif

#if !defined(SKIP_P4)
    { pg8::EpiMerge e{SA, SB, MG}; run_gemm(lds, ODM, Wcat, 1024, 1536, e); }
    xcd_barrier(xbar);
    #endif

#if !defined(SKIP_P5)
    { pg8::EpiResid<false> e{a.x, X1B, SS1}; run_gemm(lds, MG, Wout, 1024, 1024, e); }
    xcd_barrier(xbar);
    #endif

#if !defined(SKIP_P6)
    { pg8::EpiSwiGLU e{SS1, HID}; run_gemm(lds, X1B, Wgu, 5632, 1024, e); }
    xcd_barrier(xbar);
    #endif

#if !defined(SKIP_P7)
    { pg8::EpiResid<true> e{X1B, X2B, SS2}; run_gemm(lds, HID, Wdn, 1024, 2816, e); }
    xcd_barrier(xbar);
    #endif

#if !defined(SKIP_P8)
    { pg8::EpiPleA e{T2B}; run_gemm(lds, PB, Wple, 1024, 256, e); }
    { pg8::EpiPleB e{SS2, a.b_ple_gate, X2B, T2B, X3B, SS3}; run_gemm(lds, X2B, Wpg, 1024, 1024, e); }
    xcd_barrier(xbar);
    #endif

#if !defined(SKIP_P9)
    { int t9_ = threadIdx.x; asm volatile("" : "+v"(t9_)); const int lane = t9_ & 63, gw = blockIdx.x * NWAVES + __builtin_amdgcn_readfirstlane(t9_ >> 6), NGW = gridDim.x * NWAVES;
    for (int r0 = gw * 4; r0 < M_TOK; r0 += NGW * 4) {
        v4u w[4][2]; float s[4];
#pragma unroll
        for (int q = 0; q < 4; ++q) { const v4u* xr = (const v4u*)(X3B + (size_t)(r0 + q) * 1024) + lane; w[q][0] = xr[0]; w[q][1] = xr[64]; s[q] = (lane < 16) ? SS3[(size_t)(r0 + q) * 16 + lane] : 0.f; }
#pragma unroll
        for (int q = 0; q < 4; ++q) { const float rstd = __builtin_amdgcn_rsqf(wave_sum(s[q]) * (1.f / 1024.f) + NEPS);
#pragma unroll
            for (int j = 0; j < 2; ++j) { const int c = (lane + 64 * j) * 8; const f32x4 g0 = *(const f32x4*)(a.final_norm + c), g1 = *(const f32x4*)(a.final_norm + c + 4); const v4u ww = w[q][j];
                f32x4 x0, x1; x0[0] = __uint_as_float(ww.x << 16); x0[1] = __uint_as_float(ww.x & 0xffff0000u); x0[2] = __uint_as_float(ww.y << 16); x0[3] = __uint_as_float(ww.y & 0xffff0000u);
                x1[0] = __uint_as_float(ww.z << 16); x1[1] = __uint_as_float(ww.z & 0xffff0000u); x1[2] = __uint_as_float(ww.w << 16); x1[3] = __uint_as_float(ww.w & 0xffff0000u);
                float* o = a.out + (size_t)(r0 + q) * 1024 + c; __builtin_nontemporal_store(x0 * rstd * g0, (f32x4*)o); __builtin_nontemporal_store(x1 * rstd * g1, (f32x4*)(o + 4)); } }
    } }
#endif
}

extern "C" void kernel_launch(void* const* d_in, const int* in_sizes, int n_in, void* d_out, int out_size, void* d_ws, size_t ws_size, hipStream_t stream) {
    static int grid = 0;
    if (grid == 0) {
        if (n_in != 26 || out_size != M_TOK * 1024 || ws_size < WS_END) { fprintf(stderr, "kernel_launch: unexpected shapes (n_in %d out %d ws %zu)\n", n_in, out_size, ws_size); grid = -1; return; }
        int dev = 0, cus = 0, per_cu = 0;
        (void)hipGetDevice(&dev); (void)hipDeviceGetAttribute(&cus, hipDeviceAttributeMultiprocessorCount, dev);
        (void)hipFuncSetAttribute((const void*)fwd_megakernel, hipFuncAttributeMaxDynamicSharedMemorySize, LDS_BYTES);
        if (hipOccupancyMaxActiveBlocksPerMultiprocessor(&per_cu, (const void*)fwd_megakernel, NWAVES * 64, LDS_BYTES) != hipSuccess || per_cu < 1) per_cu = 1;
        (void)hipGetLastError();
        grid = cus * per_cu;
    }
    if (grid < 0) return;
    Args a{};
    const float** f = (const float**)&a;
    for (int i = 0; i < 26; ++i) f[i] = (const float*)d_in[i];
    a.out = (float*)d_out; a.ws = (unsigned char*)d_ws;
    (void)hipMemsetAsync((char*)d_ws + WS_BAR, 0, 16384, stream);
    void* args[] = {&a};
    hipError_t e = hipLaunchCooperativeKernel((const void*)fwd_megakernel, dim3(grid), dim3(NWAVES * 64), args, LDS_BYTES, stream);
    if (e != hipSuccess) fprintf(stderr, "cooperative launch failed: %s (grid %d)\n", hipGetErrorString(e), grid);
}
```

Measured before the change: 1.742 ms.

## Remap B-tile column permutation so each wave owns contiguous 64-column output spans

Changes the permuted B-row mapping in the GEMM so a wave's two N-fragments are 32 columns apart instead of 128. Each wave then writes a contiguous 64-column span, and every epilogue's column offsets, the rope and gate handling, and the SwiGLU weight interleave are adjusted to match. The goal is more contiguous, better-coalesced epilogue stores and loads, plus simpler rope masking. The risk is subtle indexing errors across many epilogues and weight-prep paths.

After: 1.745 ms, median of 2. Within noise of the previous version (+0.1%).

```diff
diff --git a/kernel.hip b/kernel.hip
--- a/kernel.hip
+++ b/kernel.hip
@@ -62,44 +62,47 @@
     static constexpr bool PERM = true, AFTER_DRAIN = false, HAS_MID = false;
     bf16_t *QD, *KD, *VD, *SA, *SB, *CKV, *CQ, *KR; float *SSQ, *SSKV; const float* bgate; const float* tabD; const float* tabM;
     __device__ __forceinline__ void operator()(const f32x4 (&acc)[2][2][4][2], const Unit& u, int wr, int wc, int fr, int fq) const {
-        const int pn = u.pn, rbase = u.pm * BM + wr * 64 + fr, lc = wc * 32 + fq * 8;
+        const int pn = u.pn, rbase = u.pm * BM + wr * 64 + fr, lc = wc * 64 + fq * 8;
         if (pn < 8) {
             bf16_t* dst = (pn < 4 ? QD : KD) + (pn & 3) * 256 + lc; const float sc = pn < 4 ? QS_D : 1.f;
-            const bool rp = ((wc & 1) == 0) && (fq < 2);
+            const bool rp = fq < 2;
             EPI_LOOP_AM { const int row = rbase + ai * HALF + m * 16; f32x4 t0 = {1.f, 0.f, 1.f, 0.f}, t1 = t0;
                 if (rp) { const f32x4* tp = (const f32x4*)(tabD + ((size_t)(row & (SEQ_LEN - 1)) * 8 + 4 * fq) * 2); t0 = tp[0]; t1 = tp[1]; }
-#pragma unroll
-                for (int bj = 0; bj < 2; ++bj) st8(dst + (size_t)row * 1024 + bj * HALF, rope4(acc[ai][bj][m][0], t0) * sc, rope4(acc[ai][bj][m][1], t1) * sc);
+                st8(dst + (size_t)row * 1024, rope4(acc[ai][0][m][0], t0) * sc, rope4(acc[ai][0][m][1], t1) * sc);
+                st8(dst + (size_t)row * 1024 + 32, acc[ai][1][m][0] * sc, acc[ai][1][m][1] * sc);
                 EPI_FENCE(); }
         } else if (pn < 12) {
             bf16_t* dst = VD + (pn - 8) * 256 + lc;
             EPI_LOOP_AM { const int row = rbase + ai * HALF + m * 16;
 #pragma unroll
-                for (int bj = 0; bj < 2; ++bj) st8(dst + (size_t)row * 1024 + bj * HALF, acc[ai][bj][m][0], acc[ai][bj][m][1]); }
+                for (int bj = 0; bj < 2; ++bj) st8(dst + (size_t)row * 1024 + bj * 32, acc[ai][bj][m][0], acc[ai][bj][m][1]); }
         } else if (pn < 20) {
             const int t = (pn - 12) & 3; bf16_t* dst = (pn < 16 ? SA : SB) + t * 256 + lc; const float* bp = bgate + (pn < 16 ? 0 : 1024) + t * 256 + lc;
             f32x4 b[2][2];
 #pragma unroll
-            for (int bj = 0; bj < 2; ++bj) { b[bj][0] = *(const f32x4*)(bp + bj * HALF); b[bj][1] = *(const f32x4*)(bp + bj * HALF + 4); }
+            for (int bj = 0; bj < 2; ++bj) { b[bj][0] = *(const f32x4*)(bp + bj * 32); b[bj][1] = *(const f32x4*)(bp + bj * 32 + 4); }
             EPI_LOOP_AM { const int row = rbase + ai * HALF + m * 16;
 #pragma unroll
-                for (int bj = 0; bj < 2; ++bj) st8nt(dst + (size_t)row * 1024 + bj * HALF, sigm4(acc[ai][bj][m][0] + b[bj][0]), sigm4(acc[ai][bj][m][1] + b[bj][1])); }
+                for (int bj = 0; bj < 2; ++bj) st8nt(dst + (size_t)row * 1024 + bj * 32, sigm4(acc[ai][bj][m][0] + b[bj][0]), sigm4(acc[ai][bj][m][1] + b[bj][1])); }
         } else if (pn == 20) {
             EPI_LOOP_AM { const int row = rbase + ai * HALF + m * 16; float s = 0.f;
 #pragma unroll
-                for (int bj = 0; bj < 2; ++bj) { st8(CKV + (size_t)row * 256 + bj * HALF + lc, acc[ai][bj][m][0], acc[ai][bj][m][1]); s += sq4(acc[ai][bj][m][0]) + sq4(acc[ai][bj][m][1]); }
+                for (int bj = 0; bj < 2; ++bj) { st8(CKV + (size_t)row * 256 + bj * 32 + lc, acc[ai][bj][m][0], acc[ai][bj][m][1]); s += sq4(acc[ai][bj][m][0]) + sq4(acc[ai][bj][m][1]); }
                 s = quad_sum(s); if (fq == 0) SSKV[(size_t)row * 4 + wc] = s; }
         } else if (pn == 21) {
             EPI_LOOP_AM { const int row = rbase + ai * HALF + m * 16; float s = 0.f;
 #pragma unroll
-                for (int bj = 0; bj < 2; ++bj) { st8(CQ + (size_t)row * 384 + bj * HALF + lc, acc[ai][bj][m][0], acc[ai][bj][m][1]); s += sq4(acc[ai][bj][m][0]) + sq4(acc[ai][bj][m][1]); }
+                for (int bj = 0; bj < 2; ++bj) { st8(CQ + (size_t)row * 384 + bj * 32 + lc, acc[ai][bj][m][0], acc[ai][bj][m][1]); s += sq4(acc[ai][bj][m][0]) + sq4(acc[ai][bj][m][1]); }
                 s = quad_sum(s); if (fq == 0) SSQ[(size_t)row * 8 + wc] = s; }
         } else {
-            EPI_LOOP_AM { const int row = rbase + ai * HALF + m * 16;
-                st8(CQ + (size_t)row * 384 + 256 + lc, acc[ai][0][m][0], acc[ai][0][m][1]);
-                float s = sq4(acc[ai][0][m][0]) + sq4(acc[ai][0][m][1]); s = quad_sum(s); if (fq == 0) SSQ[(size_t)row * 8 + 4 + wc] = s;
-                if (wc == 0) { const f32x4* tp = (const f32x4*)(tabM + ((size_t)(row & (SEQ_LEN - 1)) * 16 + 4 * fq) * 2);
-                    st8(KR + (size_t)row * 32 + fq * 8, rope4(acc[ai][1][m][0], tp[0]), rope4(acc[ai][1][m][1], tp[1])); }
+            EPI_LOOP_AM { const int row = rbase + ai * HALF + m * 16; float s = 0.f;
+                if (wc < 2) {
+#pragma unroll
+                    for (int bj = 0; bj < 2; ++bj) { st8(CQ + (size_t)row * 384 + 256 + lc + bj * 32, acc[ai][bj][m][0], acc[ai][bj][m][1]); s += sq4(acc[ai][bj][m][0]) + sq4(acc[ai][bj][m][1]); }
+                }
+                s = quad_sum(s); if (fq == 0) SSQ[(size_t)row * 8 + 4 + wc] = s;
+                if (wc == 2) { const f32x4* tp = (const f32x4*)(tabM + ((size_t)(row & (SEQ_LEN - 1)) * 16 + 4 * fq) * 2);
+                    st8(KR + (size_t)row * 32 + fq * 8, rope4(acc[ai][0][m][0], tp[0]), rope4(acc[ai][0][m][1], tp[1])); }
                 EPI_FENCE(); }
         }
     }
@@ -108,8 +111,8 @@
     static constexpr bool PERM = true, AFTER_DRAIN = false, HAS_MID = false;
     const float* SSQ; const float* tabM; bf16_t* QM;
     __device__ __forceinline__ void operator()(const f32x4 (&acc)[2][2][4][2], const Unit& u, int wr, int wc, int fr, int fq) const {
-        const int rbase = u.pm * BM + wr * 64 + fr, c0 = u.pn * BM + wc * 32 + fq * 8;
-        const int hl0 = c0 % 96, hl1 = (c0 + HALF) % 96;
+        const int rbase = u.pm * BM + wr * 64 + fr, c0 = u.pn * BM + wc * 64 + fq * 8;
+        const int hl0 = c0 % 96, hl1 = (c0 + 32) % 96;
         EPI_LOOP_AM { const int row = rbase + ai * HALF + m * 16;
             const f32x4 s0 = *(const f32x4*)(SSQ + (size_t)row * 8), s1 = *(const f32x4*)(SSQ + (size_t)row * 8 + 4);
             const float rstd = __builtin_amdgcn_rsqf(((s0[0] + s0[1]) + (s0[2] + s0[3]) + (s1[0] + s1[1]) + (s1[2] + s1[3])) * (1.f / 384.f) + NEPS) * QS_M;
@@ -117,7 +120,7 @@
 #pragma unroll
             for (int bj = 0; bj < 2; ++bj) { const int hl = bj ? hl1 : hl0; const bool rp = hl >= 64; const f32x4 id = {1.f, 0.f, 1.f, 0.f};
                 const f32x4* tp = (const f32x4*)(tb + (rp ? hl - 64 : 0)); const f32x4 t0 = rp ? tp[0] : id, t1 = rp ? tp[1] : id;
-                st8(QM + (size_t)row * 768 + c0 + bj * HALF, rope4(acc[ai][bj][m][0] * rstd, t0), rope4(acc[ai][bj][m][1] * rstd, t1)); EPI_FENCE(); }
+                st8(QM + (size_t)row * 768 + c0 + bj * 32, rope4(acc[ai][bj][m][0] * rstd, t0), rope4(acc[ai][bj][m][1] * rstd, t1)); EPI_FENCE(); }
             }
     }
 };
@@ -125,12 +128,12 @@
     static constexpr bool PERM = true, AFTER_DRAIN = false, HAS_MID = false;
     const float* SSKV; bf16_t* KVM;
     __device__ __forceinline__ void operator()(const f32x4 (&acc)[2][2][4][2], const Unit& u, int wr, int wc, int fr, int fq) const {
-        const int rbase = u.pm * BM + wr * 64 + fr, c0 = u.pn * BM + wc * 32 + fq * 8;
+        const int rbase = u.pm * BM + wr * 64 + fr, c0 = u.pn * BM + wc * 64 + fq * 8;
         EPI_LOOP_AM { const int row = rbase + ai * HALF + m * 16;
             const f32x4 s0 = *(const f32x4*)(SSKV + (size_t)row * 4);
             const float rstd = __builtin_amdgcn_rsqf(((s0[0] + s0[1]) + (s0[2] + s0[3])) * (1.f / 256.f) + NEPS);
 #pragma unroll
-            for (int bj = 0; bj < 2; ++bj) st8(KVM + (size_t)row * 1024 + c0 + bj * HALF, acc[ai][bj][m][0] * rstd, acc[ai][bj][m][1] * rstd);
+            for (int bj = 0; bj < 2; ++bj) st8(KVM + (size_t)row * 1024 + c0 + bj * 32, acc[ai][bj][m][0] * rstd, acc[ai][bj][m][1] * rstd);
             EPI_FENCE(); }
     }
 };
@@ -138,14 +141,14 @@
     static constexpr bool PERM = true, AFTER_DRAIN = false, HAS_MID = true; static constexpr int MID_T = 16;
     const bf16_t* SA; const bf16_t* SB; bf16_t* MG;
     __device__ __forceinline__ void mid(f32x4 (&acc)[2][2][4][2], const Unit& u, int wr, int wc, int fr, int fq) const {
-        int rbase = u.pm * BM + wr * 64 + fr; const int c0 = u.pn * BM + wc * 32 + fq * 8;
+        int rbase = u.pm * BM + wr * 64 + fr; const int c0 = u.pn * BM + wc * 64 + fq * 8;
         asm volatile("" : "+v"(rbase));
 #pragma unroll
         for (int ai = 0; ai < 2; ++ai)
 #pragma unroll
             for (int m = 0; m < 4; ++m) { u32x4 ga[2], gb[2];
 #pragma unroll
-                for (int bj = 0; bj < 2; ++bj) { const size_t o = (size_t)(rbase + ai * HALF + m * 16) * 1024 + c0 + bj * HALF;
+                for (int bj = 0; bj < 2; ++bj) { const size_t o = (size_t)(rbase + ai * HALF + m * 16) * 1024 + c0 + bj * 32;
                     ga[bj] = __builtin_nontemporal_load((const u32x4*)(SA + o)); gb[bj] = *(const u32x4*)(SB + o); }
                 EPI_FENCE();
 #pragma unroll
@@ -155,18 +158,18 @@
                 EPI_FENCE(); }
     }
     __device__ __forceinline__ void operator()(const f32x4 (&acc)[2][2][4][2], const Unit& u, int wr, int wc, int fr, int fq) const {
-        const int rbase = u.pm * BM + wr * 64 + fr, c0 = u.pn * BM + wc * 32 + fq * 8;
+        const int rbase = u.pm * BM + wr * 64 + fr, c0 = u.pn * BM + wc * 64 + fq * 8;
 #pragma unroll
         for (int ai = 0; ai < 2; ++ai) { u32x4 g[4][2];
 #pragma unroll
             for (int m = 0; m < 4; ++m)
 #pragma unroll
-                for (int bj = 0; bj < 2; ++bj) g[m][bj] = __builtin_nontemporal_load((const u32x4*)(SB + (size_t)(rbase + ai * HALF + m * 16) * 1024 + c0 + bj * HALF));
+                for (int bj = 0; bj < 2; ++bj) g[m][bj] = __builtin_nontemporal_load((const u32x4*)(SB + (size_t)(rbase + ai * HALF + m * 16) * 1024 + c0 + bj * 32));
             EPI_FENCE();
 #pragma unroll
             for (int m = 0; m < 4; ++m)
 #pragma unroll
-                for (int bj = 0; bj < 2; ++bj) { f32x4 g0, g1; up8(g[m][bj], g0, g1); st8(MG + (size_t)(rbase + ai * HALF + m * 16) * 1024 + c0 + bj * HALF, acc[ai][bj][m][0] * g0, acc[ai][bj][m][1] * g1); }
+                for (int bj = 0; bj < 2; ++bj) { f32x4 g0, g1; up8(g[m][bj], g0, g1); st8(MG + (size_t)(rbase + ai * HALF + m * 16) * 1024 + c0 + bj * 32, acc[ai][bj][m][0] * g0, acc[ai][bj][m][1] * g1); }
             EPI_FENCE(); }
     }
 };
@@ -174,20 +177,20 @@
     static constexpr bool PERM = true, AFTER_DRAIN = false, HAS_MID = false;
     const void* res; bf16_t* xb; float* SS;
     __device__ __forceinline__ void operator()(const f32x4 (&acc)[2][2][4][2], const Unit& u, int wr, int wc, int fr, int fq) const {
-        const int rbase = u.pm * BM + wr * 64 + fr, c0 = u.pn * BM + wc * 32 + fq * 8;
+        const int rbase = u.pm * BM + wr * 64 + fr, c0 = u.pn * BM + wc * 64 + fq * 8;
         if constexpr (RES_BF16) {
 #pragma unroll
             for (int ai = 0; ai < 2; ++ai) { u32x4 r[4][2];
 #pragma unroll
                 for (int m = 0; m < 4; ++m)
 #pragma unroll
-                    for (int bj = 0; bj < 2; ++bj) r[m][bj] = *(const u32x4*)((const bf16_t*)res + (size_t)(rbase + ai * HALF + m * 16) * 1024 + c0 + bj * HALF);
+                    for (int bj = 0; bj < 2; ++bj) r[m][bj] = *(const u32x4*)((const bf16_t*)res + (size_t)(rbase + ai * HALF + m * 16) * 1024 + c0 + bj * 32);
                 EPI_FENCE();
 #pragma unroll
                 for (int m = 0; m < 4; ++m) { const int row = rbase + ai * HALF + m * 16; float s = 0.f;
 #pragma unroll
                     for (int bj = 0; bj < 2; ++bj) { f32x4 r0, r1; up8(r[m][bj], r0, r1); const f32x4 v0 = r0 + acc[ai][bj][m][0], v1 = r1 + acc[ai][bj][m][1];
-                        st8(xb + (size_t)row * 1024 + c0 + bj * HALF, v0, v1); s += sq4(v0) + sq4(v1); }
+                        st8(xb + (size_t)row * 1024 + c0 + bj * 32, v0, v1); s += sq4(v0) + sq4(v1); }
                     s = quad_sum(s); if (fq == 0) SS[(size_t)row * 16 + u.pn * 4 + wc] = s; }
                 EPI_FENCE(); }
         } else {
@@ -198,13 +201,13 @@
 #pragma unroll
                     for (int mm = 0; mm < 2; ++mm)
 #pragma unroll
-                        for (int bj = 0; bj < 2; ++bj) { const float* p = (const float*)res + (size_t)(rbase + ai * HALF + (2 * mp + mm) * 16) * 1024 + c0 + bj * HALF; r[mm][bj][0] = __builtin_nontemporal_load((const f32x4*)p); r[mm][bj][1] = __builtin_nontemporal_load((const f32x4*)(p + 4)); }
+                        for (int bj = 0; bj < 2; ++bj) { const float* p = (const float*)res + (size_t)(rbase + ai * HALF + (2 * mp + mm) * 16) * 1024 + c0 + bj * 32; r[mm][bj][0] = __builtin_nontemporal_load((const f32x4*)p); r[mm][bj][1] = __builtin_nontemporal_load((const f32x4*)(p + 4)); }
                     EPI_FENCE();
 #pragma unroll
                     for (int mm = 0; mm < 2; ++mm) { const int m = 2 * mp + mm, row = rbase + ai * HALF + m * 16; float s = 0.f;
 #pragma unroll
                         for (int bj = 0; bj < 2; ++bj) { const f32x4 v0 = r[mm][bj][0] + acc[ai][bj][m][0], v1 = r[mm][bj][1] + acc[ai][bj][m][1];
-                            st8(xb + (size_t)row * 1024 + c0 + bj * HALF, v0, v1); s += sq4(v0) + sq4(v1); }
+                            st8(xb + (size_t)row * 1024 + c0 + bj * 32, v0, v1); s += sq4(v0) + sq4(v1); }
                         s = quad_sum(s); if (fq == 0) SS[(size_t)row * 16 + u.pn * 4 + wc] = s; }
                     EPI_FENCE(); }
         }
@@ -227,17 +230,17 @@
     static constexpr bool PERM = true, AFTER_DRAIN = false, HAS_MID = false;
     bf16_t* T;
     __device__ __forceinline__ void operator()(const f32x4 (&acc)[2][2][4][2], const Unit& u, int wr, int wc, int fr, int fq) const {
-        const int rbase = u.pm * BM + wr * 64 + fr, c0 = u.pn * BM + wc * 32 + fq * 8;
+        const int rbase = u.pm * BM + wr * 64 + fr, c0 = u.pn * BM + wc * 64 + fq * 8;
         EPI_LOOP_AM { const int row = rbase + ai * HALF + m * 16;
 #pragma unroll
-            for (int bj = 0; bj < 2; ++bj) st8(T + (size_t)row * 1024 + c0 + bj * HALF, acc[ai][bj][m][0], acc[ai][bj][m][1]); }
+            for (int bj = 0; bj < 2; ++bj) st8(T + (size_t)row * 1024 + c0 + bj * 32, acc[ai][bj][m][0], acc[ai][bj][m][1]); }
     }
 };
 struct EpiPleB {
     static constexpr bool PERM = true, AFTER_DRAIN = false, HAS_MID = false;
     const float* SS2; const float* bias; const bf16_t* X2; const bf16_t* T2; bf16_t* X3; float* SS3;
     __device__ __forceinline__ void operator()(const f32x4 (&acc)[2][2][4][2], const Unit& u, int wr, int wc, int fr, int fq) const {
-        const int rbase = u.pm * BM + wr * 64 + fr, c0 = u.pn * BM + wc * 32 + fq * 8;
+        const int rbase = u.pm * BM + wr * 64 + fr, c0 = u.pn * BM + wc * 64 + fq * 8;
 #pragma unroll
         for (int ai = 0; ai < 2; ++ai)
 #pragma unroll
@@ -245,16 +248,16 @@
 #pragma unroll
             for (int mm = 0; mm < 2; ++mm) { const int row = rbase + ai * HALF + (2 * mp + mm) * 16;
 #pragma unroll
-                for (int bj = 0; bj < 2; ++bj) { const size_t o = (size_t)row * 1024 + c0 + bj * HALF; x[mm][bj] = *(const u32x4*)(X2 + o); t[mm][bj] = *(const u32x4*)(T2 + o); }
+                for (int bj = 0; bj < 2; ++bj) { const size_t o = (size_t)row * 1024 + c0 + bj * 32; x[mm][bj] = *(const u32x4*)(X2 + o); t[mm][bj] = *(const u32x4*)(T2 + o); }
                 rs[mm] = rstd16(SS2 + (size_t)row * 16); }
             EPI_FENCE();
 #pragma unroll
             for (int mm = 0; mm < 2; ++mm) { const int m = 2 * mp + mm, row = rbase + ai * HALF + m * 16; float s = 0.f;
 #pragma unroll
-                for (int bj = 0; bj < 2; ++bj) { const f32x4 b0 = *(const f32x4*)(bias + c0 + bj * HALF), b1 = *(const f32x4*)(bias + c0 + bj * HALF + 4);
+                for (int bj = 0; bj < 2; ++bj) { const f32x4 b0 = *(const f32x4*)(bias + c0 + bj * 32), b1 = *(const f32x4*)(bias + c0 + bj * 32 + 4);
                     f32x4 x0, x1, t0, t1; up8(x[mm][bj], x0, x1); up8(t[mm][bj], t0, t1);
                     const f32x4 v0 = x0 + t0 * sigm4(acc[ai][bj][m][0] * rs[mm] + b0), v1 = x1 + t1 * sigm4(acc[ai][bj][m][1] * rs[mm] + b1);
-                    st8(X3 + (size_t)row * 1024 + c0 + bj * HALF, v0, v1); s += sq4(v0) + sq4(v1); }
+                    st8(X3 + (size_t)row * 1024 + c0 + bj * 32, v0, v1); s += sq4(v0) + sq4(v1); }
                 s = quad_sum(s); if (fq == 0) SS3[(size_t)row * 16 + u.pn * 4 + wc] = s; }
             EPI_FENCE(); }
     }
@@ -265,10 +268,11 @@
     const int K = g.K, nt = K / BK;
     unsigned voffA[2], voffB[2];
 #pragma unroll
-    for (int i = 0; i < 2; ++i) { int R, C; stage_rc(tid * 16 + i * 8192, R, C); const int Rb = Epi::PERM ? ((R & ~31) + perm32(R & 31)) : R;
+    for (int i = 0; i < 2; ++i) { int R, C; stage_rc(tid * 16 + i * 8192, R, C); const int Rb = Epi::PERM ? (64 * (R >> 5) + perm32(R & 31)) : R;
         voffA[i] = (unsigned)(R * K + C) * 2u; voffB[i] = (unsigned)(Rb * K + C) * 2u; }
     const size_t kstep = (size_t)(BK * 2);
     const size_t hstep = (size_t)HALF * K * 2;
+    const size_t hstepB = Epi::PERM ? (size_t)32 * K * 2 : hstep;
     const size_t tstep = 2 * hstep;
     const unsigned ldsw = (unsigned)wid * 1024u;
     const int aoff = lds_byte(wr * 64 + fr, fq * 8), boff = lds_byte(wc * 32 + fr, fq * 8);
@@ -299,16 +303,16 @@
     const char* cA = (const char*)g.A + (size_t)cur.pm * tstep; const char* cB = (const char*)g.Bt + (size_t)cur.pn * tstep;
     S.a_ready(cur);
     if constexpr (SP2) {
-        PG8_STAGE(PG8_SB(0, 0), cB, voffB); PG8_STAGE(PG8_SB(0, 1), cB + hstep, voffB); PG8_STAGE(PG8_SA(0, 0), cA, voffA); PG8_STAGE(PG8_SA(0, 1), cA + hstep, voffA);
+        PG8_STAGE(PG8_SB(0, 0), cB, voffB); PG8_STAGE(PG8_SB(0, 1), cB + hstepB, voffB); PG8_STAGE(PG8_SA(0, 0), cA, voffA); PG8_STAGE(PG8_SA(0, 1), cA + hstep, voffA);
         if (wr == 1) PG8_BAR;
         PG8_WAIT_V(2); PG8_BAR;
-        PG8_STAGE(PG8_SB(1, 0), cB + kstep, voffB); PG8_STAGE(PG8_SA(1, 0), cA + kstep, voffA); PG8_STAGE(PG8_SB(1, 1), cB + hstep + kstep, voffB);
+        PG8_STAGE(PG8_SB(1, 0), cB + kstep, voffB); PG8_STAGE(PG8_SA(1, 0), cA + kstep, voffA); PG8_STAGE(PG8_SB(1, 1), cB + hstepB + kstep, voffB);
         PG8_WAIT_V(6); PG8_BAR;
     } else {
-        PG8_STAGE(PG8_SB(0, 0), cB, voffB); PG8_STAGE(PG8_SA(0, 0), cA, voffA); PG8_STAGE(PG8_SB(0, 1), cB + hstep, voffB); PG8_STAGE(PG8_SA(0, 1), cA + hstep, voffA);
+        PG8_STAGE(PG8_SB(0, 0), cB, voffB); PG8_STAGE(PG8_SA(0, 0), cA, voffA); PG8_STAGE(PG8_SB(0, 1), cB + hstepB, voffB); PG8_STAGE(PG8_SA(0, 1), cA + hstep, voffA);
         if (wr == 1) PG8_BAR;
         PG8_WAIT_V(4); PG8_BAR;
-        PG8_STAGE(PG8_SB(1, 0), cB + kstep, voffB); PG8_STAGE(PG8_SA(1, 0), cA + kstep, voffA); PG8_STAGE(PG8_SB(1, 1), cB + hstep + kstep, voffB);
+        PG8_STAGE(PG8_SB(1, 0), cB + kstep, voffB); PG8_STAGE(PG8_SA(1, 0), cA + kstep, voffA); PG8_STAGE(PG8_SB(1, 1), cB + hstepB + kstep, voffB);
         PG8_WAIT_V(6); PG8_BAR;
     }
     for (;;) {
@@ -324,11 +328,11 @@
             if constexpr (SP2) {
             PG8_LDB(B0, 0, 0); PG8_LDB(B1, 0, 1); PG8_SCHED; PG8_LDA(At, 0, 0); PG8_STAGE(PG8_SA(1, 1), a1 + hstep, voffA);
             PG8_WAIT_V(8); PG8_WAIT_L(0); PG8_BAR; PG8_MMA(0, 0, At, B0); PG8_MMA(0, 1, At, B1); PG8_BAR; PG8_SCHED;
-            PG8_LDA(At, 0, 1); PG8_STAGE(PG8_SB(0, 0), b2, voffB); PG8_STAGE(PG8_SB(0, 1), b2 + hstep, voffB); PG8_STAGE(PG8_SA(0, 0), a2, voffA);
+            PG8_LDA(At, 0, 1); PG8_STAGE(PG8_SB(0, 0), b2, voffB); PG8_STAGE(PG8_SB(0, 1), b2 + hstepB, voffB); PG8_STAGE(PG8_SA(0, 0), a2, voffA);
             PG8_WAIT_V(8); PG8_WAIT_L(0); PG8_BAR; PG8_MMA(1, 0, At, B0); PG8_MMA(1, 1, At, B1); PG8_BAR; PG8_SCHED;
             PG8_LDB(B0, 1, 0); PG8_LDB(B1, 1, 1); PG8_SCHED; PG8_LDA(At, 1, 0); PG8_STAGE(PG8_SA(0, 1), a2 + hstep, voffA);
             PG8_WAIT_V(8); PG8_WAIT_L(0); PG8_BAR; PG8_MMA(0, 0, At, B0); PG8_MMA(0, 1, At, B1); PG8_BAR; PG8_SCHED;
-            PG8_LDA(At, 1, 1); PG8_STAGE(PG8_SB(1, 0), b3, voffB); PG8_STAGE(PG8_SB(1, 1), b3 + hstep, voffB); PG8_STAGE(PG8_SA(1, 0), a3, voffA);
+            PG8_LDA(At, 1, 1); PG8_STAGE(PG8_SB(1, 0), b3, voffB); PG8_STAGE(PG8_SB(1, 1), b3 + hstepB, voffB); PG8_STAGE(PG8_SA(1, 0), a3, voffA);
             PG8_WAIT_V(8); PG8_WAIT_L(0); PG8_BAR; PG8_MMA(1, 0, At, B0); PG8_MMA(1, 1, At, B1); PG8_BAR; PG8_SCHED;
             } else {
             PG8_LDB(B0, 0, 0); PG8_SCHED; PG8_LDA(At, 0, 0); PG8_STAGE(PG8_SA(1, 1), a1 + hstep, voffA);
@@ -337,7 +341,7 @@
             PG8_BAR; PG8_WAIT_L(0); PG8_MMA(0, 1, At, B1); PG8_BAR;
             PG8_LDA(At, 0, 1); PG8_STAGE(PG8_SA(0, 0), a2, voffA);
             PG8_BAR; PG8_WAIT_L(0); PG8_MMA(1, 0, At, B0); PG8_BAR; PG8_SCHED;
-            PG8_STAGE(PG8_SB(0, 1), b2 + hstep, voffB);
+            PG8_STAGE(PG8_SB(0, 1), b2 + hstepB, voffB);
             PG8_WAIT_V(6); PG8_BAR; PG8_MMA(1, 1, At, B1); PG8_BAR;
             PG8_LDB(B0, 1, 0); PG8_SCHED; PG8_LDA(At, 1, 0); PG8_STAGE(PG8_SA(0, 1), a2 + hstep, voffA);
             PG8_WAIT_L(8); PG8_BAR; PG8_WAIT_L(0); PG8_MMA(0, 0, At, B0); PG8_BAR; PG8_SCHED;
@@ -345,7 +349,7 @@
             PG8_BAR; PG8_WAIT_L(0); PG8_MMA(0, 1, At, B1); PG8_BAR;
             PG8_LDA(At, 1, 1); PG8_STAGE(PG8_SA(1, 0), a3, voffA);
             PG8_BAR; PG8_WAIT_L(0); PG8_MMA(1, 0, At, B0); PG8_BAR; PG8_SCHED;
-            PG8_STAGE(PG8_SB(1, 1), b3 + hstep, voffB);
+            PG8_STAGE(PG8_SB(1, 1), b3 + hstepB, voffB);
             PG8_WAIT_V(6); PG8_BAR; PG8_MMA(1, 1, At, B1); PG8_BAR;
             }
         }
@@ -694,7 +698,7 @@
         else if (n < 5792) { const int hl = n - 5760; col = 3712 + ((hl & 1) ? (hl >> 1) + 16 : (hl >> 1)); }
         else col = -1;
     } else if (kind == 2) { const int h = n / 96, hl = n % 96; int s = hl; if (hl >= 64) { const int r = hl - 64; s = 64 + ((r & 1) ? (r >> 1) + 16 : (r >> 1)); } col = h * 96 + s;
-    } else if (kind == 3) { const int pn = n >> 8, r = n & 255; if (r < 128) col = pn * 128 + r; else { base = W2; col = pn * 128 + (r - 128); } }
+    } else if (kind == 3) { const int pn = n >> 8, r = n & 255; col = pn * 128 + (r >> 6) * 32 + (r & 31); if (r & 32) base = W2; }
     const float* src = base + (size_t)(k0 + ks) * ld + (col >= 0 ? col : 0);
     float v[32];
 #pragma unroll
```
